# Kernel optimization log

Measured on AMD Instinct MI355X. Metric: run time of the kernel, lower is better.

Reference implementation:

```python
"""Hybrid interleaved diffusion backbone: 4 layers alternating (A) grouped 2-D Fourier token mixing and (B) bidirectional multi-scale retention. Every branch is widened and SiLU-gated Mamba style, pre-RMSNorm'd and adaLN-modulated. Context tokens form an un-noised prefix that shares all layer weights.
Inputs: x (BATCH, SEQ, D_MODEL) latent tokens, c (BATCH, D_MODEL) conditioning vector,
ctx (BATCH, CTX_LEN, D_MODEL) context tokens, c_ctx (D_MODEL,) learned context modulation vector, plus per-layer weights.
Output: (BATCH, SEQ, D_MODEL) final-RMSNorm'd latent stream.
"""
import jax, jax.numpy as jnp
from jax import lax

D_MODEL = 1024
BATCH = 8
SEQ = 2048
DEPTH = 4

GRID_W = 64
CTX_LEN = 256
N_MIXERS = 2
EXPAND = 2
D_BRANCH = EXPAND * D_MODEL
FNET_GROUPS = 8
FNET_GROUP_DIM = D_BRANCH // FNET_GROUPS
RET_QK_DIM = 256
RET_HEADS = D_MODEL // RET_QK_DIM
RET_V_DIM = D_BRANCH // RET_HEADS
RET_CHUNK = 128
RET_IN_DIM = 2 * RET_HEADS * RET_QK_DIM + 2 * D_BRANCH
ROPE_BASE = 10000.0
EPS = 1e-6
N_FNET_LAYERS = (DEPTH + 1) // 2
N_RET_LAYERS = DEPTH // 2


def rmsnorm(x, g):
    xf = x.astype(jnp.float32)
    y = xf * lax.rsqrt(jnp.mean(xf * xf, axis=-1, keepdims=True) + EPS) * g.astype(jnp.float32)
    return y.astype(x.dtype)


def ada_params(cond, w, b):
    m = jax.nn.silu(cond) @ w + b
    return jnp.split(m, 3, axis=-1)


def fourier_mixer(h, w_in, w_out):
    b, l, _ = h.shape
    u, z = jnp.split(h @ w_in, 2, axis=-1)
    ug = u.astype(jnp.float32).reshape(b, l, FNET_GROUPS, FNET_GROUP_DIM)
    y = jnp.fft.fft2(ug, axes=(1, 3), norm='ortho').real
    y = y.reshape(b, l, D_BRANCH).astype(h.dtype)
    return (y * jax.nn.silu(z)) @ w_out


def axial_rope(t, row, col):
    half = t.shape[-1] // 2
    nf = half // 2
    freqs = ROPE_BASE ** (-jnp.arange(nf, dtype=jnp.float32) / nf)

    def rot(xp, pos):
        ang = pos[:, None] * freqs[None, :]
        cos = jnp.cos(ang)[None, :, None, :]
        sin = jnp.sin(ang)[None, :, None, :]
        x1, x2 = xp[..., :nf], xp[..., nf:]
        return jnp.concatenate([x1 * cos - x2 * sin, x1 * sin + x2 * cos], axis=-1)

    return jnp.concatenate([rot(t[..., :half], row), rot(t[..., half:], col)], axis=-1)


def ret_projections(h, w_in):
    b, l, _ = h.shape
    hq = RET_HEADS * RET_QK_DIM
    p = h @ w_in
    q, k, v, z = jnp.split(p, [hq, 2 * hq, 2 * hq + D_BRANCH], axis=-1)
    q = q.astype(jnp.float32).reshape(b, l, RET_HEADS, RET_QK_DIM)
    k = k.astype(jnp.float32).reshape(b, l, RET_HEADS, RET_QK_DIM) * (RET_QK_DIM ** -0.5)
    v = v.astype(jnp.float32).reshape(b, l, RET_HEADS, RET_V_DIM)
    return q, k, v, z


def chunk_retention(q, k, v, log_g, r0):
    b, h, l, _ = q.shape
    dv = v.shape[-1]
    n = l // RET_CHUNK
    idx = jnp.arange(RET_CHUNK, dtype=jnp.float32)
    diff = idx[:, None] - idx[None, :]
    dec_intra = jnp.where(diff[None] >= 0.0,
                          jnp.exp(jnp.maximum(diff, 0.0)[None] * log_g[:, None, None]), 0.0)
    dec_cross = jnp.exp((idx + 1.0)[None, :] * log_g[:, None])
    dec_state = jnp.exp((RET_CHUNK - 1.0 - idx)[None, :] * log_g[:, None])
    dec_chunk = jnp.exp(RET_CHUNK * log_g)[:, None, None]

    def to_chunks(t):
        return jnp.moveaxis(t.reshape(b, h, n, RET_CHUNK, t.shape[-1]), 2, 0)

    def step(r, qkv):
        qc, kc, vc = qkv
        s = jnp.einsum('bhjd,bhmd->bhjm', qc, kc) * dec_intra
        o = (jnp.einsum('bhjm,bhme->bhje', s, vc)
             + jnp.einsum('bhjd,bhde->bhje', qc, r) * dec_cross[..., None])
        r = dec_chunk * r + jnp.einsum('bhmd,bhme->bhde', kc * dec_state[..., None], vc)
        return r, o

    r, o = lax.scan(step, r0, (to_chunks(q), to_chunks(k), to_chunks(v)))
    o = jnp.moveaxis(o, 0, 2).reshape(b, h, l, dv)
    return o, r


def bi_retention(q, k, v, log_g_f, log_g_b, r0_f, r0_b):
    o_f, r_f = chunk_retention(q, k, v, log_g_f, r0_f)
    flip = lambda t: jnp.flip(t, axis=2)
    o_b, r_b = chunk_retention(flip(q), flip(k), flip(v), log_g_b, r0_b)
    return o_f + flip(o_b), r_f, r_b


def ret_output(o, z, w_out):
    b, h, l, dv = o.shape
    o = o * lax.rsqrt(jnp.mean(o * o, axis=-1, keepdims=True) + EPS)
    o = jnp.transpose(o, (0, 2, 1, 3)).reshape(b, l, h * dv).astype(z.dtype)
    return (o * jax.nn.silu(z)) @ w_out


def retention_mixer(h_lat, h_ctx, w_in, w_out, decay, row, col, need_ctx_out):
    log_g = jnp.log1p(-jnp.exp2(decay.astype(jnp.float32)))
    ql, kl, vl, zl = ret_projections(h_lat, w_in)
    qc, kc, vc, zc = ret_projections(h_ctx, w_in)
    ql = axial_rope(ql, row, col)
    kl = axial_rope(kl, row, col)
    tr = lambda t: jnp.transpose(t, (0, 2, 1, 3))
    b = h_lat.shape[0]
    zeros = jnp.zeros((b, RET_HEADS, RET_QK_DIM, RET_V_DIM), jnp.float32)
    oc, r_f, r_b = bi_retention(tr(qc), tr(kc), tr(vc), log_g[0], log_g[1], zeros, zeros)
    ol, _, _ = bi_retention(tr(ql), tr(kl), tr(vl), log_g[0], log_g[1], r_f, r_b)
    out_lat = ret_output(ol, zl, w_out)
    out_ctx = ret_output(oc, zc, w_out) if need_ctx_out else None
    return out_lat, out_ctx


def setup_inputs(seed: int = 0) -> dict:
    key = jax.random.key(seed)
    ks = jax.random.split(key, 16)
    f32 = jnp.float32
    nrm = lambda k, s: jax.random.normal(k, s, f32)
    return {
        'x': nrm(ks[0], (BATCH, SEQ, D_MODEL)),
        'c': nrm(ks[1], (BATCH, D_MODEL)),
        'ctx': nrm(ks[2], (BATCH, CTX_LEN, D_MODEL)),
        'c_ctx': nrm(ks[3], (D_MODEL,)),
        'norm_g': 1.0 + 0.02 * nrm(ks[4], (DEPTH, D_MODEL)),
        'ada_w': nrm(ks[5], (DEPTH, D_MODEL, 3 * D_MODEL)) * (0.5 * D_MODEL ** -0.5),
        'ada_b': 0.01 * nrm(ks[6], (DEPTH, 3 * D_MODEL)),
        'fnet_w_in': nrm(ks[7], (N_FNET_LAYERS, D_MODEL, 2 * D_BRANCH)) * D_MODEL ** -0.5,
        'fnet_w_out': nrm(ks[8], (N_FNET_LAYERS, D_BRANCH, D_MODEL)) * D_BRANCH ** -0.5,
        'ret_w_in': nrm(ks[9], (N_RET_LAYERS, D_MODEL, RET_IN_DIM)) * D_MODEL ** -0.5,
        'ret_w_out': nrm(ks[10], (N_RET_LAYERS, D_BRANCH, D_MODEL)) * D_BRANCH ** -0.5,
        'ret_decay': (-5.0 - jnp.arange(RET_HEADS, dtype=f32))[None, None, :]
                     + 0.1 * nrm(ks[11], (N_RET_LAYERS, 2, RET_HEADS)),
        'final_g': 1.0 + 0.02 * nrm(ks[12], (D_MODEL,)),
    }


def reference(x, c, ctx, c_ctx, norm_g, ada_w, ada_b, fnet_w_in, fnet_w_out,
              ret_w_in, ret_w_out, ret_decay, final_g):
    n_lat = x.shape[1]
    rows = n_lat // GRID_W
    pos = jnp.arange(rows * GRID_W)
    row = (pos // GRID_W).astype(jnp.float32)
    col = (pos % GRID_W).astype(jnp.float32)
    for i in range(DEPTH):
        last = i == DEPTH - 1
        sh_l, sc_l, gt_l = ada_params(c, ada_w[i], ada_b[i])
        sh_c, sc_c, gt_c = ada_params(c_ctx, ada_w[i], ada_b[i])
        hl = rmsnorm(x, norm_g[i]) * (1.0 + sc_l[:, None, :]) + sh_l[:, None, :]
        hc = rmsnorm(ctx, norm_g[i]) * (1.0 + sc_c) + sh_c
        j = i // N_MIXERS
        if i % N_MIXERS == 0:
            ol = fourier_mixer(hl, fnet_w_in[j], fnet_w_out[j])
            oc = None if last else fourier_mixer(hc, fnet_w_in[j], fnet_w_out[j])
        else:
            ol, oc = retention_mixer(hl, hc, ret_w_in[j], ret_w_out[j], ret_decay[j],
                                     row, col, not last)
        x = x + gt_l[:, None, :] * ol
        if not last:
            ctx = ctx + gt_c * oc
    return rmsnorm(x, final_g)
```

## Files before the change

kernel.hip:

```cpp
#include <hip/hip_runtime.h>
#include <cstdio>
#include <cstdint>

#ifndef MK_PER_PHASE_LAUNCH
#define MK_PER_PHASE_LAUNCH 0
#endif

#define LAS __attribute__((address_space(3)))
#define GAS __attribute__((address_space(1)))
typedef unsigned short bf16_t;
typedef short bf16x8 __attribute__((ext_vector_type(8)));
typedef float f32x4 __attribute__((ext_vector_type(4)));
typedef float f32x16 __attribute__((ext_vector_type(16)));
typedef unsigned u32x4 __attribute__((ext_vector_type(4)));
typedef unsigned u32x2 __attribute__((ext_vector_type(2)));

constexpr int DM = 1024, NB = 8, SEQ = 2048, CTXL = 256, DBR = 2048, NLAYER = 4;
constexpr int NLAT = NB * SEQ, NCTX = NB * CTXL, NTOK = NLAT + NCTX;
constexpr float EPS = 1e-6f;

constexpr size_t MiB = 1u << 20;
constexpr size_t KiB = 1024;
constexpr size_t WS_CTL = 0, CTL_ZERO_BYTES = 64 * KiB;
constexpr size_t WS_ADA = 256 * KiB;
constexpr size_t WS_TC = 768 * KiB;
constexpr size_t WS_ROPE = 1024 * KiB;
constexpr size_t WS_CS256 = 1088 * KiB;
constexpr size_t WS_RINV = 1344 * KiB;
constexpr size_t WS_XCTX = 2 * MiB;
constexpr size_t WS_W = 10 * MiB;
constexpr size_t WS_R = 26 * MiB;
constexpr size_t WS_H = WS_R;
constexpr size_t WS_Z = WS_R + 36 * MiB;
constexpr size_t WS_UTL = WS_R + 108 * MiB;
constexpr size_t WS_UTC = WS_R + 172 * MiB;
constexpr size_t WS_CS = WS_R + 180 * MiB;
constexpr size_t WS_Q = WS_R;
constexpr size_t WS_K = WS_R + 36 * MiB;
constexpr size_t WS_V = WS_R + 72 * MiB;
constexpr size_t WS_OF = WS_R + 144 * MiB;
constexpr size_t WS_SSP = WS_R + 216 * MiB;
constexpr size_t WS_SA = WS_W;
constexpr size_t WS_SB = WS_R + 219 * MiB;
constexpr size_t WS_END = 256 * MiB;
static_assert(WS_SSP + (size_t)NTOK * 32 * 4 <= WS_SB && WS_SB + 10 * MiB <= WS_END && WS_CS + 16 * MiB <= WS_END && WS_RINV + 288 * KiB <= WS_XCTX, "ws map");

constexpr int LDS_BYTES = 147456;
constexpr int RING_BYTES = 131072;
constexpr int SC_V_OFF = 0;
constexpr int SC_RT_OFF = 16384;
constexpr int SC_K_OFF = 16384 + 33792;
constexpr int MISC_OFF = 145408;
static_assert(SC_K_OFF + 65536 <= MISC_OFF && MISC_OFF + 512 <= LDS_BYTES, "lds map");

__device__ __forceinline__ unsigned f2bf(float f) { unsigned u = __builtin_bit_cast(unsigned, f); return (u + 0x7fffu + ((u >> 16) & 1u)) >> 16; }
__device__ __forceinline__ unsigned pk2(float lo, float hi) { return f2bf(lo) | (f2bf(hi) << 16); }
__device__ __forceinline__ float bflo(unsigned w) { return __builtin_bit_cast(float, w << 16); }
__device__ __forceinline__ float bfhi(unsigned w) { return __builtin_bit_cast(float, w & 0xffff0000u); }
__device__ __forceinline__ float bf1(bf16_t h) { return __builtin_bit_cast(float, (unsigned)h << 16); }
__device__ __forceinline__ float silu_f(float x) { return x * __builtin_amdgcn_rcpf(1.f + __expf(-x)); }
__device__ __forceinline__ float shx(float v, int o, int lane) { return __builtin_bit_cast(float, __builtin_amdgcn_ds_bpermute((lane ^ o) << 2, __builtin_bit_cast(int, v))); }
__device__ __forceinline__ float wave_sum(float v, int lane) {
#pragma unroll
    for (int o = 1; o < 64; o <<= 1) v += shx(v, o, lane);
    return v;
}

namespace pg8 {
constexpr int BM = 256, BK = 64, HALF = 128, HTB = HALF * BK * 2, STAGE_BYTES = 8 * HTB, NXCD = 8, WGM = 8;
__host__ __device__ __forceinline__ int lds_byte(int r, int c) { const int st = (r >> 4) * 2 + (c >> 5), rr = r & 15, cc = c & 31, ob = rr * 64 + cc * 2; return st * 1024 + (ob ^ (((ob >> 9) & 1) << 5)); }
__host__ __device__ __forceinline__ void stage_rc(int b, int& R, int& C) { const int st = b / 1024, sb = b % 1024, swz = sb ^ (((sb >> 9) & 1) << 5); R = (st >> 1) * 16 + swz / 64; C = (st & 1) * 32 + (swz % 64) / 2; }
__host__ __device__ __forceinline__ int perm32(int rho) { const int n = rho >> 4, i = rho & 15; return 8 * (i >> 2) + 4 * n + (i & 3); }
struct Unit { int pm, pn; };
struct Gemm { const bf16_t* A; const bf16_t* Bt; int lda, ldb, K; };
struct TileOrder {
    int nM, nN, nwg, G, c;
    __device__ void init(int nM_, int nN_, int G_, int c_) { nM = nM_; nN = nN_; nwg = nM * nN; G = G_; c = c_; }
    __device__ bool next(int i, Unit& u) const {
        const long L = (long)i * G + c; if (L >= nwg) return false;
        int wgid = (int)L; { const int q = nwg / NXCD, r = nwg % NXCD, xcd = wgid % NXCD, off = wgid / NXCD; wgid = (xcd < r ? xcd * (q + 1) : r * (q + 1) + (xcd - r) * q) + off; }
        const int nig = WGM * nN, gid = wgid / nig, fm = gid * WGM, gsz = (nM - fm) < WGM ? (nM - fm) : WGM;
        u.pm = fm + ((wgid % nig) % gsz); u.pn = (wgid % nig) / gsz; return true;
    }
};
__device__ __forceinline__ unsigned cvt_pk_bf16(float lo, float hi) { unsigned r; asm volatile("v_cvt_pk_bf16_f32 %0, %1, %2" : "=v"(r) : "v"(lo), "v"(hi)); return r; }

template <class Epi, class Sched, bool ALIGN_EPI = true, bool SP2 = true>
__device__ __forceinline__ void gemm_phase(LAS unsigned char* lds, int wv, const Gemm g, const Sched& S, const Epi& E) {
    int tid; { int l_; asm volatile("v_mbcnt_lo_u32_b32 %0, -1, 0\n\tv_mbcnt_hi_u32_b32 %0, -1, %0" : "=v"(l_)); tid = wv * 64 + l_; }
    const int wid = __builtin_amdgcn_readfirstlane(tid >> 6), lane = tid & 63, wr = wid >> 2, wc = wid & 3, fr = lane & 15, fq = lane >> 4;
    const int K = g.K, nt = K / BK;
    unsigned voffA[2], voffB[2];
#pragma unroll
    for (int i = 0; i < 2; ++i) { int R, C; stage_rc(tid * 16 + i * 8192, R, C); const int Rb = Epi::PERM ? ((R & ~31) + perm32(R & 31)) : R;
        voffA[i] = (unsigned)(R * g.lda + C) * 2u; voffB[i] = (unsigned)(Rb * g.ldb + C) * 2u; }
    const size_t kstep = (size_t)(BK * 2);
    const size_t hstepA = (size_t)HALF * g.lda * 2, hstepB = (size_t)HALF * g.ldb * 2;
    const size_t tstepA = 2 * hstepA, tstepB = 2 * hstepB;
    const unsigned ldsw = (unsigned)wid * 1024u;
    const int aoff = lds_byte(wr * 64 + fr, fq * 8), boff = lds_byte(wc * 32 + fr, fq * 8);
#define PG8_SA(b, h) (((b) * 2 + (h)) * HTB)
#define PG8_SB(b, h) ((4 + (b) * 2 + (h)) * HTB)
#define PG8_STAGE(bufoff, gbase, voff) do { _Pragma("unroll") for (int _i = 0; _i < 2; ++_i) \
        __builtin_amdgcn_global_load_lds((const unsigned*)((const char*)(gbase) + (voff)[_i]), (LAS unsigned*)(lds + (bufoff) + ldsw + _i * 8192), 16, 0, 0); } while (0)
#define PG8_LDA(dst, b, h) do { _Pragma("unroll") for (int m = 0; m < 4; ++m) _Pragma("unroll") for (int k = 0; k < 2; ++k) dst[m][k] = *(const LAS bf16x8*)(lds + PG8_SA(b, h) + aoff + m * 2048 + k * 1024); } while (0)
#define PG8_LDB(dst, b, h) do { _Pragma("unroll") for (int n = 0; n < 2; ++n) _Pragma("unroll") for (int k = 0; k < 2; ++k) dst[n][k] = *(const LAS bf16x8*)(lds + PG8_SB(b, h) + boff + n * 2048 + k * 1024); } while (0)
#define PG8_MMA(ai, bj, At, Bt) do { __builtin_amdgcn_s_setprio(1); _Pragma("unroll") for (int m = 0; m < 4; ++m) _Pragma("unroll") for (int n = 0; n < 2; ++n) _Pragma("unroll") for (int k = 0; k < 2; ++k) \
        acc[ai][bj][m][n] = __builtin_amdgcn_mfma_f32_16x16x32_bf16(Bt[n][k], At[m][k], acc[ai][bj][m][n], 0, 0, 0); __builtin_amdgcn_s_setprio(0); } while (0)
#define PG8_WAIT_V(n) asm volatile("s_waitcnt vmcnt(" #n ")" ::: "memory")
#define PG8_WAIT_L(n) asm volatile("s_waitcnt lgkmcnt(" #n ")" ::: "memory")
#define PG8_BAR __builtin_amdgcn_s_barrier()
#define PG8_SCHED __builtin_amdgcn_sched_barrier(0)
    Unit cur, nxt; int ui = 0;
    if (!S.next(0, cur)) return;
    f32x4 acc[2][2][4][2];
#pragma unroll
    for (int a = 0; a < 2; ++a)
#pragma unroll
        for (int b = 0; b < 2; ++b)
#pragma unroll
            for (int m = 0; m < 4; ++m)
#pragma unroll
                for (int n = 0; n < 2; ++n) acc[a][b][m][n] = (f32x4){0.f, 0.f, 0.f, 0.f};
    bf16x8 At[4][2], B0[2][2], B1[2][2];
    const char* cA = (const char*)g.A + (size_t)cur.pm * tstepA; const char* cB = (const char*)g.Bt + (size_t)cur.pn * tstepB;
    if constexpr (SP2) {
        PG8_STAGE(PG8_SB(0, 0), cB, voffB); PG8_STAGE(PG8_SB(0, 1), cB + hstepB, voffB); PG8_STAGE(PG8_SA(0, 0), cA, voffA); PG8_STAGE(PG8_SA(0, 1), cA + hstepA, voffA);
        if (wr == 1) PG8_BAR;
        PG8_WAIT_V(2); PG8_BAR;
        PG8_STAGE(PG8_SB(1, 0), cB + kstep, voffB); PG8_STAGE(PG8_SA(1, 0), cA + kstep, voffA); PG8_STAGE(PG8_SB(1, 1), cB + hstepB + kstep, voffB);
        PG8_WAIT_V(6); PG8_BAR;
    } else {
        PG8_STAGE(PG8_SB(0, 0), cB, voffB); PG8_STAGE(PG8_SA(0, 0), cA, voffA); PG8_STAGE(PG8_SB(0, 1), cB + hstepB, voffB); PG8_STAGE(PG8_SA(0, 1), cA + hstepA, voffA);
        if (wr == 1) PG8_BAR;
        PG8_WAIT_V(4); PG8_BAR;
        PG8_STAGE(PG8_SB(1, 0), cB + kstep, voffB); PG8_STAGE(PG8_SA(1, 0), cA + kstep, voffA); PG8_STAGE(PG8_SB(1, 1), cB + hstepB + kstep, voffB);
        PG8_WAIT_V(6); PG8_BAR;
    }
    for (;;) {
        const bool has_next = S.next(ui + 1, nxt);
        const char* nA = has_next ? (const char*)g.A + (size_t)nxt.pm * tstepA : cA; const char* nB = has_next ? (const char*)g.Bt + (size_t)nxt.pn * tstepB : cB;
        for (int t = 0; t < nt; t += 2) {
            const bool last = (t == nt - 2);
            const char* a1 = cA + (size_t)(t + 1) * kstep;
            const char* a2 = last ? nA : cA + (size_t)(t + 2) * kstep; const char* b2 = last ? nB : cB + (size_t)(t + 2) * kstep;
            const char* a3 = a2 + kstep; const char* b3 = b2 + kstep;
            if constexpr (SP2) {
            PG8_LDB(B0, 0, 0); PG8_LDB(B1, 0, 1); PG8_SCHED; PG8_LDA(At, 0, 0); PG8_STAGE(PG8_SA(1, 1), a1 + hstepA, voffA);
            PG8_WAIT_V(8); PG8_WAIT_L(0); PG8_BAR; PG8_MMA(0, 0, At, B0); PG8_MMA(0, 1, At, B1); PG8_BAR; PG8_SCHED;
            PG8_LDA(At, 0, 1); PG8_STAGE(PG8_SB(0, 0), b2, voffB); PG8_STAGE(PG8_SB(0, 1), b2 + hstepB, voffB); PG8_STAGE(PG8_SA(0, 0), a2, voffA);
            PG8_WAIT_V(8); PG8_WAIT_L(0); PG8_BAR; PG8_MMA(1, 0, At, B0); PG8_MMA(1, 1, At, B1); PG8_BAR; PG8_SCHED;
            PG8_LDB(B0, 1, 0); PG8_LDB(B1, 1, 1); PG8_SCHED; PG8_LDA(At, 1, 0); PG8_STAGE(PG8_SA(0, 1), a2 + hstepA, voffA);
            PG8_WAIT_V(8); PG8_WAIT_L(0); PG8_BAR; PG8_MMA(0, 0, At, B0); PG8_MMA(0, 1, At, B1); PG8_BAR; PG8_SCHED;
            PG8_LDA(At, 1, 1); PG8_STAGE(PG8_SB(1, 0), b3, voffB); PG8_STAGE(PG8_SB(1, 1), b3 + hstepB, voffB); PG8_STAGE(PG8_SA(1, 0), a3, voffA);
            PG8_WAIT_V(8); PG8_WAIT_L(0); PG8_BAR; PG8_MMA(1, 0, At, B0); PG8_MMA(1, 1, At, B1); PG8_BAR; PG8_SCHED;
            } else {
            PG8_LDB(B0, 0, 0); PG8_SCHED; PG8_LDA(At, 0, 0); PG8_STAGE(PG8_SA(1, 1), a1 + hstepA, voffA);
            PG8_WAIT_L(8); PG8_BAR; PG8_WAIT_L(0); PG8_MMA(0, 0, At, B0); PG8_BAR; PG8_SCHED;
            PG8_LDB(B1, 0, 1); PG8_STAGE(PG8_SB(0, 0), b2, voffB);
            PG8_BAR; PG8_WAIT_L(0); PG8_MMA(0, 1, At, B1); PG8_BAR;
            PG8_LDA(At, 0, 1); PG8_STAGE(PG8_SA(0, 0), a2, voffA);
            PG8_BAR; PG8_WAIT_L(0); PG8_MMA(1, 0, At, B0); PG8_BAR; PG8_SCHED;
            PG8_STAGE(PG8_SB(0, 1), b2 + hstepB, voffB);
            PG8_WAIT_V(6); PG8_BAR; PG8_MMA(1, 1, At, B1); PG8_BAR;
            PG8_LDB(B0, 1, 0); PG8_SCHED; PG8_LDA(At, 1, 0); PG8_STAGE(PG8_SA(0, 1), a2 + hstepA, voffA);
            PG8_WAIT_L(8); PG8_BAR; PG8_WAIT_L(0); PG8_MMA(0, 0, At, B0); PG8_BAR; PG8_SCHED;
            PG8_LDB(B1, 1, 1); PG8_STAGE(PG8_SB(1, 0), b3, voffB);
            PG8_BAR; PG8_WAIT_L(0); PG8_MMA(0, 1, At, B1); PG8_BAR;
            PG8_LDA(At, 1, 1); PG8_STAGE(PG8_SA(1, 0), a3, voffA);
            PG8_BAR; PG8_WAIT_L(0); PG8_MMA(1, 0, At, B0); PG8_BAR; PG8_SCHED;
            PG8_STAGE(PG8_SB(1, 1), b3 + hstepB, voffB);
            PG8_WAIT_V(6); PG8_BAR; PG8_MMA(1, 1, At, B1); PG8_BAR;
            }
        }
        if constexpr (ALIGN_EPI) { if (wr == 0) PG8_BAR; }
        E(acc, cur, wr, wc, fr, fq);
        if (!has_next) break;
#pragma unroll
        for (int a = 0; a < 2; ++a)
#pragma unroll
            for (int b = 0; b < 2; ++b)
#pragma unroll
                for (int m = 0; m < 4; ++m)
#pragma unroll
                    for (int n = 0; n < 2; ++n) acc[a][b][m][n] = (f32x4){0.f, 0.f, 0.f, 0.f};
        cur = nxt; cA = nA; cB = nB; ++ui;
        if constexpr (ALIGN_EPI) { if (wr == 1) PG8_BAR; }
    }
    PG8_WAIT_V(0);
    if constexpr (!ALIGN_EPI) { if (wr == 0) PG8_BAR; }
    PG8_BAR;
#undef PG8_SA
#undef PG8_SB
#undef PG8_STAGE
#undef PG8_LDA
#undef PG8_LDB
#undef PG8_MMA
#undef PG8_WAIT_V
#undef PG8_WAIT_L
#undef PG8_BAR
#undef PG8_SCHED
}
}
using pg8::cvt_pk_bf16;
typedef const f32x4 (&AccRef)[2][2][4][2];

struct EpiSilu {
    static constexpr bool PERM = true;
    bf16_t* O; int ldc;
    __device__ __forceinline__ void operator()(AccRef acc, const pg8::Unit& u, int wr, int wc, int fr, int fq) const {
        const int row0 = u.pm * 256 + wr * 64 + fr, col0 = u.pn * 256 + wc * 32 + 8 * fq;
#pragma unroll
        for (int ai = 0; ai < 2; ++ai)
#pragma unroll
            for (int m = 0; m < 4; ++m) { bf16_t* rowp = O + (size_t)(row0 + ai * 128 + m * 16) * ldc + col0;
#pragma unroll
                for (int bj = 0; bj < 2; ++bj) { const f32x4 v0 = acc[ai][bj][m][0], v1 = acc[ai][bj][m][1]; u32x4 w;
                    w.x = cvt_pk_bf16(silu_f(v0[0]), silu_f(v0[1])); w.y = cvt_pk_bf16(silu_f(v0[2]), silu_f(v0[3]));
                    w.z = cvt_pk_bf16(silu_f(v1[0]), silu_f(v1[1])); w.w = cvt_pk_bf16(silu_f(v1[2]), silu_f(v1[3]));
                    *(u32x4*)(rowp + bj * 128) = w; } }
    }
};
struct EpiUT {
    static constexpr bool PERM = true;
    bf16_t* UTl; bf16_t* UTc;
    __device__ __forceinline__ void operator()(AccRef acc, const pg8::Unit& u, int wr, int wc, int fr, int fq) const {
        const int feat0 = u.pm * 256 + wr * 64 + fr; bf16_t* base; int L;
        if (u.pn < 64) { const int b = u.pn >> 3, l0 = (u.pn & 7) * 256; base = UTl + (size_t)b * 2048 * 2048 + l0; L = 2048; }
        else { const int b = u.pn - 64; base = UTc + (size_t)b * 2048 * 256; L = 256; }
        const int col0 = wc * 32 + 8 * fq;
#pragma unroll
        for (int ai = 0; ai < 2; ++ai)
#pragma unroll
            for (int m = 0; m < 4; ++m) { bf16_t* rowp = base + (size_t)(feat0 + ai * 128 + m * 16) * L + col0;
#pragma unroll
                for (int bj = 0; bj < 2; ++bj) { const f32x4 v0 = acc[ai][bj][m][0], v1 = acc[ai][bj][m][1]; u32x4 w;
                    w.x = cvt_pk_bf16(v0[0], v0[1]); w.y = cvt_pk_bf16(v0[2], v0[3]); w.z = cvt_pk_bf16(v1[0], v1[1]); w.w = cvt_pk_bf16(v1[2], v1[3]);
                    *(u32x4*)(rowp + bj * 128) = w; } }
    }
};
__device__ __forceinline__ void dft_row_out(bf16_t* zrow, int mi0, const float (&d)[8], const float (&mr)[8]) {
    const u32x4 zd = *(const u32x4*)(zrow + mi0); const u32x4 zm = *(const u32x4*)(zrow + 248 - mi0);
    u32x4 o; o.x = cvt_pk_bf16(d[0] * bflo(zd.x), d[1] * bfhi(zd.x)); o.y = cvt_pk_bf16(d[2] * bflo(zd.y), d[3] * bfhi(zd.y));
    o.z = cvt_pk_bf16(d[4] * bflo(zd.z), d[5] * bfhi(zd.z)); o.w = cvt_pk_bf16(d[6] * bflo(zd.w), d[7] * bfhi(zd.w));
    *(u32x4*)(zrow + mi0) = o;
    bf16_t* mp = zrow + 248 - mi0;
    mp[1] = (bf16_t)f2bf(mr[7] * bfhi(zm.x));
    *(unsigned*)(mp + 2) = cvt_pk_bf16(mr[6] * bflo(zm.y), mr[5] * bfhi(zm.y));
    u32x2 w; w.x = cvt_pk_bf16(mr[4] * bflo(zm.z), mr[3] * bfhi(zm.z)); w.y = cvt_pk_bf16(mr[2] * bflo(zm.w), mr[1] * bfhi(zm.w));
    *(u32x2*)(mp + 4) = w;
    if (mi0 >= 8) mp[8] = (bf16_t)f2bf(mr[0] * bf1(mp[8]));
}
template <bool FOLD> struct EpiDft {
    static constexpr bool PERM = true;
    bf16_t* Z; int L; int tok_base; const float* AH;
    __device__ __forceinline__ void operator()(AccRef acc, const pg8::Unit& u, int wr, int wc, int fr, int fq) const {
        const int b = u.pn >> 3, g = u.pn & 7, k0 = u.pm * 128 + wr * 64 + fr, mi0 = wc * 32 + 8 * fq;
        f32x4 ah[2] = {(f32x4){0.f, 0.f, 0.f, 0.f}, (f32x4){0.f, 0.f, 0.f, 0.f}}; float ahn = 0.f;
        if (FOLD) { const float* ap = AH + (size_t)b * 2048 + g * 256; ah[0] = *(const f32x4*)(ap + mi0) * 0.022097087f; ah[1] = *(const f32x4*)(ap + mi0 + 4) * 0.022097087f; ahn = ap[128] * 0.022097087f; }
#pragma unroll
        for (int m = 0; m < 4; ++m) {
            const int k = k0 + 16 * m; bf16_t* zrow = Z + (size_t)(tok_base + b * L + k) * 2048 + g * 256;
            bf16_t* zmir = Z + (size_t)(tok_base + b * L + (L - k)) * 2048 + g * 256;
            const float sg = (k & 1) ? -1.f : 1.f;
            float dm[8], sm[8];
#pragma unroll
            for (int n = 0; n < 2; ++n) { f32x4 P = acc[0][0][m][n]; const f32x4 Q = acc[1][1][m][n]; if (FOLD) P = P + ah[n] * sg;
#pragma unroll
                for (int e = 0; e < 4; ++e) { dm[4 * n + e] = P[e] - Q[e]; sm[4 * n + e] = P[e] + Q[e]; }
                if (n == 0 && mi0 == 0) { dm[0] = P[0]; sm[0] = P[0]; } }
            dft_row_out(zrow, mi0, dm, sm);
            if (FOLD && k >= 1) dft_row_out(zmir, mi0, sm, dm);
            if (wc == 0 && fq == 0) { const float yn = acc[0][1][m][0][0] + (FOLD ? ahn * sg : 0.f);
                zrow[128] = (bf16_t)f2bf(yn * bf1(zrow[128]));
                if (FOLD && k >= 1) zmir[128] = (bf16_t)f2bf(yn * bf1(zmir[128])); }
            asm volatile("" ::: "memory");
        }
    }
};
struct EpiResid {
    static constexpr bool PERM = false;
    const float* xin_lat; const float* xin_ctx; float* xout_lat; float* xout_ctx; const float* gate;
    __device__ __forceinline__ void operator()(AccRef acc, const pg8::Unit& u, int wr, int wc, int fr, int fq) const {
        const int row0 = u.pm * 256 + wr * 64 + fr, col0 = u.pn * 256 + wc * 32 + 4 * fq;
        const bool lat = u.pm < 64; const int r = lat ? (u.pm >> 3) : 8;
        const float* xi = lat ? xin_lat : xin_ctx - (size_t)NLAT * DM; float* xo = lat ? xout_lat : xout_ctx - (size_t)NLAT * DM;
        const float* gp = gate + r * 3072 + col0;
        f32x4 gv[2][2];
#pragma unroll
        for (int bj = 0; bj < 2; ++bj)
#pragma unroll
            for (int n = 0; n < 2; ++n) gv[bj][n] = *(const f32x4*)(gp + bj * 128 + n * 16);
#pragma unroll
        for (int ai = 0; ai < 2; ++ai)
#pragma unroll
            for (int m = 0; m < 4; ++m) { const size_t off = (size_t)(row0 + ai * 128 + m * 16) * DM + col0;
#pragma unroll
                for (int bj = 0; bj < 2; ++bj)
#pragma unroll
                    for (int n = 0; n < 2; ++n) { const f32x4 xv = *(const f32x4*)(xi + off + bj * 128 + n * 16);
                        *(f32x4*)(xo + off + bj * 128 + n * 16) = xv + gv[bj][n] * acc[ai][bj][m][n]; }
                asm volatile("" ::: "memory"); }
    }
};
struct EpiQKV {
    static constexpr bool PERM = true;
    bf16_t* Q; bf16_t* K; bf16_t* V; const float* rcos; const float* rsin;
    __device__ __forceinline__ void operator()(AccRef acc, const pg8::Unit& u, int wr, int wc, int fr, int fq) const {
        const int row0 = u.pm * 256 + wr * 64 + fr, c0 = wc * 32 + 8 * fq;
        if (u.pn >= 8) {
#pragma unroll
            for (int ai = 0; ai < 2; ++ai)
#pragma unroll
                for (int m = 0; m < 4; ++m) { bf16_t* rowp = V + (size_t)(row0 + ai * 128 + m * 16) * 2048 + (u.pn - 8) * 256 + c0;
#pragma unroll
                    for (int bj = 0; bj < 2; ++bj) { const f32x4 v0 = acc[ai][bj][m][0], v1 = acc[ai][bj][m][1]; u32x4 w;
                        w.x = cvt_pk_bf16(v0[0], v0[1]); w.y = cvt_pk_bf16(v0[2], v0[3]); w.z = cvt_pk_bf16(v1[0], v1[1]); w.w = cvt_pk_bf16(v1[2], v1[3]);
                        *(u32x4*)(rowp + bj * 128) = w; } }
            return;
        }
        const bool isk = u.pn >= 4, lat = u.pm < 64; const int h = u.pn & 3; bf16_t* dst = isk ? K : Q; const float sc = isk ? 0.0625f : 1.0f;
        const int i0 = 16 * wc + 4 * fq;
#pragma unroll
        for (int ai = 0; ai < 2; ++ai)
#pragma unroll
            for (int m = 0; m < 4; ++m) { const int row = row0 + ai * 128 + m * 16, l = row & 2047; bf16_t* rowp = dst + (size_t)row * 1024 + h * 256 + c0;
#pragma unroll
                for (int bj = 0; bj < 2; ++bj) { f32x4 x1 = acc[ai][bj][m][0], x2 = acc[ai][bj][m][1];
                    if (lat) { const int pos = bj == 0 ? (l >> 6) : (l & 63); const f32x4 cv = *(const f32x4*)(rcos + pos * 64 + i0), sv = *(const f32x4*)(rsin + pos * 64 + i0);
                        const f32x4 o1 = x1 * cv - x2 * sv, o2 = x1 * sv + x2 * cv; x1 = o1; x2 = o2; }
                    x1 = x1 * sc; x2 = x2 * sc; u32x4 w;
                    w.x = cvt_pk_bf16(x1[0], x1[1]); w.y = cvt_pk_bf16(x1[2], x1[3]); w.z = cvt_pk_bf16(x2[0], x2[1]); w.w = cvt_pk_bf16(x2[2], x2[3]);
                    *(u32x4*)(rowp + bj * 128) = w; } }
    }
};
struct EpiZGate {
    static constexpr bool PERM = true;
    const bf16_t* O; const float* rinv; bf16_t* AO;
    __device__ __forceinline__ void operator()(AccRef acc, const pg8::Unit& u, int wr, int wc, int fr, int fq) const {
        const int row0 = u.pm * 256 + wr * 64 + fr, col0 = u.pn * 256 + wc * 32 + 8 * fq, head = u.pn >> 1;
#pragma unroll
        for (int ai = 0; ai < 2; ++ai)
#pragma unroll
            for (int m = 0; m < 4; ++m) { const int row = row0 + ai * 128 + m * 16; const float rv = rinv[row * 4 + head];
#pragma unroll
                for (int bj = 0; bj < 2; ++bj) { const size_t off = (size_t)row * 2048 + col0 + bj * 128; const u32x4 o = *(const u32x4*)(O + off);
                    const f32x4 v0 = acc[ai][bj][m][0], v1 = acc[ai][bj][m][1]; u32x4 w;
                    w.x = cvt_pk_bf16(bflo(o.x) * rv * silu_f(v0[0]), bfhi(o.x) * rv * silu_f(v0[1])); w.y = cvt_pk_bf16(bflo(o.y) * rv * silu_f(v0[2]), bfhi(o.y) * rv * silu_f(v0[3]));
                    w.z = cvt_pk_bf16(bflo(o.z) * rv * silu_f(v1[0]), bfhi(o.z) * rv * silu_f(v1[1])); w.w = cvt_pk_bf16(bflo(o.w) * rv * silu_f(v1[2]), bfhi(o.w) * rv * silu_f(v1[3]));
                    *(u32x4*)(AO + off) = w; } }
    }
};

#define XB_TMO      128
#define XB_XCNT(j)  (256  + 64 * (j))
#define XB_XSUB(j)  (1280 + 64 * (j))
#define XB_XGEN(j)  (2304 + 64 * (j))
#define XB_TOP      3328
#define XB_TOPGEN   3392
#define XCD_BAR_WORDS 3456
#define XB_SPIN_CAP (1u << 18)
__device__ __forceinline__ unsigned xb_ld(unsigned* p)              { return __hip_atomic_load(p, __ATOMIC_RELAXED, __HIP_MEMORY_SCOPE_AGENT); }
__device__ __forceinline__ unsigned xb_add(unsigned* p, unsigned v) { return __hip_atomic_fetch_add(p, v, __ATOMIC_RELAXED, __HIP_MEMORY_SCOPE_AGENT); }
__device__ __forceinline__ unsigned xb_xcc_id() { return (unsigned)__builtin_amdgcn_s_getreg((3 << 11) | 20) & 0xFu; }
#define XB_SPIN(cond, bar) do { unsigned _sp = 0; while (cond) { __builtin_amdgcn_s_sleep(1); \
    if ((++_sp & 255u) == 0u) { if (xb_ld(&(bar)[XB_TMO])) break; if (_sp > XB_SPIN_CAP) { atomicAdd(&(bar)[XB_TMO], 1u); break; } } } } while (0)
struct XcdBarrier { unsigned* bar; unsigned x; volatile LAS unsigned* st; };
__device__ __forceinline__ XcdBarrier xcd_barrier_post(unsigned* bar, volatile LAS unsigned* st) {
    XcdBarrier b; b.bar = bar; b.x = xb_xcc_id(); b.st = st;
    if (threadIdx.x == 0) (void)xb_add(&bar[XB_XCNT(b.x)], 1u);
    return b;
}
__device__ __forceinline__ void xcd_barrier_complete(unsigned* bar, unsigned x, unsigned& nloc, unsigned& nx) {
    const unsigned G = gridDim.x * gridDim.y * gridDim.z;
    unsigned sum, cnt, mine, sp = 0u;
    for (;;) {
        sum = 0u; cnt = 0u; mine = 0u;
#pragma unroll
        for (unsigned j = 0; j < 16; ++j) { const unsigned c = xb_ld(&bar[XB_XCNT(j)]); sum += c; cnt += (c > 0u) ? 1u : 0u; mine = (j == x) ? c : mine; }
        if (sum == G) break;
        __builtin_amdgcn_s_sleep(1);
        if ((++sp & 255u) == 0u) { if (xb_ld(&bar[XB_TMO])) break; if (sp > XB_SPIN_CAP) { atomicAdd(&bar[XB_TMO], 1u); break; } }
    }
    nloc = mine > 0u ? mine : 1u; nx = cnt > 0u ? cnt : 1u;
}
__device__ __forceinline__ void xcd_barrier(const XcdBarrier& b) {
    asm volatile("s_waitcnt vmcnt(0)" ::: "memory");
    __syncthreads();
    if (threadIdx.x == 0) {
        unsigned* bar = b.bar;
        __builtin_amdgcn_s_waitcnt(0);
        unsigned nloc = b.st[0], nx = b.st[1];
        if (nloc == 0u) { xcd_barrier_complete(bar, b.x, nloc, nx); b.st[0] = nloc; b.st[1] = nx; }
        const unsigned old = xb_add(&bar[XB_XSUB(b.x)], 1u);
        const unsigned gen = old / nloc;
        if (old + 1u == (gen + 1u) * nloc) {
            __builtin_amdgcn_fence(__ATOMIC_RELEASE, "agent");
            asm volatile("s_waitcnt vmcnt(0)" ::: "memory");
            const unsigned og = xb_add(&bar[XB_TOP], 1u);
            const unsigned tg = og / nx;
            if (og + 1u == (tg + 1u) * nx) xb_add(&bar[XB_TOPGEN], 1u);
            else XB_SPIN(xb_ld(&bar[XB_TOPGEN]) == tg, bar);
            __builtin_amdgcn_fence(__ATOMIC_ACQUIRE, "agent");
            xb_add(&bar[XB_XGEN(b.x)], 1u);
            asm volatile("s_waitcnt vmcnt(0)" ::: "memory");
        } else {
            XB_SPIN(xb_ld(&bar[XB_XGEN(b.x)]) == gen, bar);
            __builtin_amdgcn_fence(__ATOMIC_ACQUIRE, "agent");
            asm volatile("s_waitcnt vmcnt(0)" ::: "memory");
        }
    }
    __syncthreads();
}

struct Args { const float* in[13]; float* out; unsigned char* ws; int ph_lo, ph_hi, pad0, pad1; };
struct Frame {
    LAS unsigned char* lds;
    int vcu, G, wv;
    unsigned char* ws;
};
__device__ __forceinline__ int lane_id() { int l; asm volatile("v_mbcnt_lo_u32_b32 %0, -1, 0\n\tv_mbcnt_hi_u32_b32 %0, -1, %0" : "=v"(l)); return l; }
__device__ __forceinline__ unsigned char* launder_ptr(unsigned char* p) {
    unsigned lo = (unsigned)(unsigned long long)p, hi = (unsigned)((unsigned long long)p >> 32);
    asm volatile("" : "+s"(lo), "+s"(hi));
    return (unsigned char*)(((unsigned long long)hi << 32) | lo);
}
#define PHASE_IDS() int tid = F.wv * 64 + lane_id(); asm volatile("" : "+v"(tid)); const int lane = tid & 63, wave = __builtin_amdgcn_readfirstlane(tid >> 6); (void)lane; (void)wave; \
    unsigned char* ws = launder_ptr(F.ws); (void)ws
#define LDS_WAIT() asm volatile("s_waitcnt lgkmcnt(0)" ::: "memory")

__device__ __forceinline__ int qk_pos(int d) { const int half = d >> 7, n = (d >> 6) & 1, i = d & 63; return 128 * half + 8 * (i >> 2) + 4 * n + (i & 3); }
template <int MODE>
__device__ __forceinline__ void transpose_item(const float* W, int K, int N, int n_begin, bf16_t* WT, LAS float* scr, int item, int nblk, int lane) {
    const int kb = item / nblk, nb = item % nblk, k0 = 64 * kb, n0 = n_begin + 32 * nb;
#pragma unroll 8
    for (int i = 0; i < 32; ++i) { const int kk = 2 * i + (lane >> 5); scr[kk * 33 + (lane & 31)] = W[(size_t)(k0 + kk) * N + n0 + (lane & 31)]; }
    LDS_WAIT(); asm volatile("" ::: "memory");
    const int c = lane & 7;
#pragma unroll
    for (int j = 0; j < 4; ++j) { const int n = (lane >> 3) + 8 * j; const LAS float* s = scr + (8 * c) * 33 + n;
        u32x4 o; o.x = pk2(s[0 * 33], s[1 * 33]); o.y = pk2(s[2 * 33], s[3 * 33]); o.z = pk2(s[4 * 33], s[5 * 33]); o.w = pk2(s[6 * 33], s[7 * 33]);
        int nn = n0 + n - n_begin;
        if (MODE == 1) { const int na = n0 + n; nn = (na < 2048) ? ((na & ~255) + qk_pos(na & 255)) : na; }
        *(u32x4*)(WT + (size_t)nn * K + k0 + 8 * c) = o; }
    LDS_WAIT(); asm volatile("" ::: "memory");
}
__device__ __forceinline__ void fold_task(const float* Win  , const float* TC, bf16_t* WfT, int t, int lane) {
    const int g = t >> 8, p0 = ((t >> 5) & 7) * 32, kk0 = (t & 31) * 32, s = lane >> 5, li = lane & 31;
    f32x16 acc;
#pragma unroll
    for (int i = 0; i < 16; ++i) acc[i] = 0.f;
    const float* wrow = Win + (size_t)(kk0 + li) * 4096 + g * 256 + 4 * s;
    const float* tcol = TC + p0 + li;
#pragma unroll 4
    for (int tp = 0; tp < 32; ++tp) {
        const f32x4 wv = *(const f32x4*)(wrow + 8 * tp);
#pragma unroll
        for (int uu = 0; uu < 4; ++uu) { const float a = tcol[(8 * tp + 4 * s + uu) * 256]; acc = __builtin_amdgcn_mfma_f32_32x32x2f32(a, wv[uu], acc, 0, 0, 0); }
    }
#pragma unroll
    for (int i = 0; i < 16; ++i) { const int row = (i & 3) + 8 * (i >> 2) + 4 * s; WfT[(size_t)(g * 256 + p0 + row) * 1024 + kk0 + li] = (bf16_t)f2bf(acc[i]); }
}

__device__ __forceinline__ void p0_phase(Frame& F, const Args& a) {
    PHASE_IDS();
    float* ADA = (float*)(ws + WS_ADA);
    const float* c = a.in[1]; const float* cctx = a.in[3]; const float* ada_w = a.in[5]; const float* ada_b = a.in[6];
    LAS float* sl = (LAS float*)F.lds;
    LAS float* part = (LAS float*)(F.lds + 36864);
    bool loaded = false;
#ifndef DBG_P0
#define DBG_P0 3
#endif
    if (DBG_P0 & 1)
    for (int u = F.vcu; u < 192; u += F.G) {
        if (!loaded) { for (int idx = tid; idx < 9 * 1024; idx += 512) { const int r = idx >> 10, k = idx & 1023; const float x = r < 8 ? c[r * 1024 + k] : cctx[k]; sl[idx] = x / (1.f + expf(-x)); } loaded = true; }
        __syncthreads();
        const int i = u / 48, n0 = (u % 48) * 64;
        float acc[9];
#pragma unroll
        for (int r = 0; r < 9; ++r) acc[r] = 0.f;
        const float* wp = ada_w + ((size_t)i * 1024 + wave * 128) * 3072 + n0 + lane;
#pragma unroll 8
        for (int kk = 0; kk < 128; ++kk) { const float wv = wp[(size_t)kk * 3072]; const int k = wave * 128 + kk;
#pragma unroll
            for (int r = 0; r < 9; ++r) acc[r] += sl[r * 1024 + k] * wv; }
#pragma unroll
        for (int r = 0; r < 9; ++r) part[(wave * 9 + r) * 64 + lane] = acc[r];
        __syncthreads();
        for (int idx = tid; idx < 576; idx += 512) { const int r = idx >> 6, l = idx & 63; float s = 0.f;
#pragma unroll
            for (int w = 0; w < 8; ++w) s += part[(w * 9 + r) * 64 + l];
            ADA[(i * 9 + r) * 3072 + n0 + l] = s + ada_b[i * 3072 + n0 + l]; }
    }
    if (!(DBG_P0 & 2)) return;
    const int gt = F.vcu * 512 + tid, NT = F.G * 512;
    float* TC = (float*)(ws + WS_TC);
    for (int idx = gt; idx < 65536; idx += NT) { const int cc = idx >> 8, p = idx & 255; float v;
        if (p < 128) v = cospif((float)((p * cc) & 255) * (1.f / 128.f));
        else if (p == 128) v = (cc & 1) ? -1.f : 1.f;
        else v = sinpif((float)(((p - 128) * cc) & 255) * (1.f / 128.f));
        TC[idx] = v * 0.0625f; }
    float* RC = (float*)(ws + WS_ROPE); float* RS = RC + 4096;
    for (int idx = gt; idx < 4096; idx += NT) { const int pos = idx >> 6, i = idx & 63; const float freq = powf(10000.0f, -(float)i / 64.0f); const float ang = (float)pos * freq;
        RC[idx] = cosf(ang); RS[idx] = sinf(ang); }
    bf16_t* CS256 = (bf16_t*)(ws + WS_CS256);
    for (int idx = gt; idx < 512 * 256; idx += NT) { const int row = idx >> 8, l = idx & 255, kt = row >> 8, hf = (row >> 7) & 1, k = kt * 128 + (row & 127);
        const float x = (float)((k * l) & 255) * (1.f / 128.f); const float v = (hf ? sinpif(x) : cospif(x)) * 0.0625f; CS256[idx] = (bf16_t)f2bf(v); }
}

__device__ __forceinline__ void norm_row(const float* xrow, const float* ng, const float* adar  , bf16_t* orow, int lane) {
    const f32x4* xr = (const f32x4*)xrow + lane;
    f32x4 v[4]; float s = 0.f;
#pragma unroll
    for (int j = 0; j < 4; ++j) { v[j] = xr[64 * j]; s += (v[j].x * v[j].x + v[j].y * v[j].y) + (v[j].z * v[j].z + v[j].w * v[j].w); }
    const float rinv = rsqrtf(wave_sum(s, lane) * (1.f / DM) + EPS);
    unsigned long long* o8 = (unsigned long long*)orow + lane;
#pragma unroll
    for (int j = 0; j < 4; ++j) { const int col = 4 * lane + 256 * j; const f32x4 g = *(const f32x4*)(ng + col), sh = *(const f32x4*)(adar + col), sc = *(const f32x4*)(adar + 1024 + col);
        const f32x4 y = v[j] * rinv * g * (sc + 1.0f) + sh;
        o8[64 * j] = (unsigned long long)pk2(y.x, y.y) | ((unsigned long long)pk2(y.z, y.w) << 32); }
}
__device__ __forceinline__ void norm_rows(Frame& F, const Args& a, int layer, bf16_t* H) {
    PHASE_IDS();
    const float* xl = layer == 0 ? a.in[0] : a.out; const float* xc = layer == 0 ? a.in[2] : (const float*)(ws + WS_XCTX);
    const float* ng = a.in[4] + layer * DM; const float* ADA = (const float*)(ws + WS_ADA) + layer * 9 * 3072;
    const int gw = F.vcu * 8 + wave, NGW = F.G * 8;
    for (int m = gw; m < NTOK; m += NGW) {
        const bool lat = m < NLAT; const int r = lat ? (m >> 11) : 8;
        const float* xrow = lat ? xl + (size_t)m * DM : xc + (size_t)(m - NLAT) * DM;
        norm_row(xrow, ng, ADA + r * 3072, H + (size_t)m * DM, lane);
    }
}
__device__ __forceinline__ void n_phase(Frame& F, const Args& a, int layer) {
    PHASE_IDS();
    const bool fourier = (layer & 1) == 0; const int j = layer >> 1;
    norm_rows(F, a, layer, (bf16_t*)(ws + (fourier ? WS_H : WS_OF)));
    LAS float* scr = (LAS float*)(F.lds + wave * 16384);
    const int gw = F.vcu * 8 + wave, NGW = F.G * 8;
    bf16_t* W1 = (bf16_t*)(ws + WS_W);
    if (fourier) {
        const float* win = a.in[7] + (size_t)j * 1024 * 4096; const float* wout = a.in[8] + (size_t)j * 2048 * 1024;
        bf16_t* WfoT = W1 + (size_t)4096 * 1024;
        for (int t = gw; t < 2048; t += NGW) fold_task(win, (const float*)(ws + WS_TC), W1, t, lane);
        for (int it = gw; it < 16 * 64; it += NGW) transpose_item<0>(win, 1024, 4096, 2048, W1 + (size_t)2048 * 1024, scr, it, 64, lane);
        for (int it = gw; it < 32 * 32; it += NGW) transpose_item<0>(wout, 2048, 1024, 0, WfoT, scr, it, 32, lane);
        bf16_t* CS = (bf16_t*)(ws + WS_CS);
        const int gt = F.vcu * 512 + tid, NT = F.G * 512;
        for (int ch = gt; ch < 2048 * 128; ch += NT) { const int row = ch >> 7, l0 = (ch & 127) * 8, kt = row >> 8, hf = (row >> 7) & 1, k = kt * 128 + (row & 127);
            unsigned w[4];
#pragma unroll
            for (int e = 0; e < 4; ++e) { float v[2];
#pragma unroll
                for (int q = 0; q < 2; ++q) { const int l = l0 + 2 * e + q; const float x = (float)((k * l) & 2047) * (1.f / 1024.f); v[q] = (hf ? sinpif(x) : cospif(x)) * 0.022097087f; }
                w[e] = pk2(v[0], v[1]); }
            *(u32x4*)(CS + (size_t)row * 1024 + l0) = (u32x4){w[0], w[1], w[2], w[3]}; }
    } else {
        const float* win = a.in[9] + (size_t)j * 1024 * 6144; const float* wout = a.in[10] + (size_t)j * 2048 * 1024;
        bf16_t* WroT = W1 + (size_t)6144 * 1024;
        for (int it = gw; it < 16 * 192; it += NGW) transpose_item<1>(win, 1024, 6144, 0, W1, scr, it, 192, lane);
        for (int it = gw; it < 32 * 32; it += NGW) transpose_item<0>(wout, 2048, 1024, 0, WroT, scr, it, 32, lane);
    }
}

__device__ __forceinline__ void fold_phase(Frame& F) {
    PHASE_IDS();
    const bf16_t* UT = (const bf16_t*)(ws + WS_UTL); bf16_t* UTF = (bf16_t*)(ws + WS_H); float* AH = (float*)(ws + WS_RINV);
    LAS bf16_t* scr = (LAS bf16_t*)(F.lds + wave * 4096);
    const int gw = F.vcu * 8 + wave, NGW = F.G * 8;
    for (int row = gw; row < 8 * 2048; row += NGW) {
        const GAS u32x4* src = (const GAS u32x4*)(UT + (size_t)row * 2048);
        u32x4 v[4];
#pragma unroll
        for (int i = 0; i < 4; ++i) v[i] = src[lane + 64 * i];
#pragma unroll
        for (int i = 0; i < 4; ++i) *(LAS u32x4*)(scr + 8 * (lane + 64 * i)) = v[i];
        LDS_WAIT(); asm volatile("" ::: "memory");
        const float sg = ((row & 255) <= 128) ? 1.f : -1.f;
        const int l0 = 16 * lane; unsigned o[8];
#pragma unroll
        for (int i = 0; i < 8; ++i) { float y[2];
#pragma unroll
            for (int q = 0; q < 2; ++q) { const int l = l0 + 2 * i + q; const float a = bf1(scr[l]); const float m = (l == 0) ? 0.f : bf1(scr[2048 - (l == 0 ? 1 : l)]); y[q] = a + sg * m; }
            o[i] = pk2(y[0], y[1]); }
        GAS u32x4* dst = (GAS u32x4*)(UTF + (size_t)row * 1024 + l0);
        dst[0] = (u32x4){o[0], o[1], o[2], o[3]}; dst[1] = (u32x4){o[4], o[5], o[6], o[7]};
        if (lane == 0) AH[row] = bf1(scr[1024]);
        LDS_WAIT(); asm volatile("" ::: "memory");
    }
}
__device__ __forceinline__ void nyq_row_phase(Frame& F) {
    PHASE_IDS();
    const bf16_t* UTF = (const bf16_t*)(ws + WS_H); const float* AH = (const float*)(ws + WS_RINV); bf16_t* Z = (bf16_t*)(ws + WS_Z);
    const int gw = F.vcu * 8 + wave, NGW = F.G * 8;
    for (int t = gw; t < 64 * 129; t += NGW) {
        const int bg = t / 129, mt = t - bg * 129, b = bg >> 3, g = bg & 7; const int row = b * 2048 + g * 256 + mt;
        const GAS u32x4* src = (const GAS u32x4*)(UTF + (size_t)row * 1024);
        float s = 0.f;
#pragma unroll
        for (int i = 0; i < 2; ++i) { const u32x4 v = src[lane + 64 * i]; s += (bflo(v.x) - bfhi(v.x)) + (bflo(v.y) - bfhi(v.y)) + (bflo(v.z) - bfhi(v.z)) + (bflo(v.w) - bfhi(v.w)); }
        s = wave_sum(s, lane);
        const float y = (s + AH[row]) * 0.022097087f;
        bf16_t* zrow = Z + (size_t)(b * 2048 + 1024) * 2048 + g * 256;
        if (lane == 0) zrow[mt] = (bf16_t)f2bf(y * bf1(zrow[mt]));
        if (lane == 1 && mt >= 1 && mt <= 127) zrow[256 - mt] = (bf16_t)f2bf(y * bf1(zrow[256 - mt]));
    }
}
__device__ __forceinline__ bf16_t* s_chunk(unsigned char* ws, int h, int rc) {
    return rc < 64 ? (bf16_t*)(ws + WS_SA) + ((size_t)(h * 64 + rc) << 14) : (bf16_t*)(ws + WS_SB) + ((size_t)(h * 80 + rc - 64) << 14);
}
struct DiagOrder { int G, c; __device__ bool next(int i, pg8::Unit& u) const { const int L = i * G + c; if (L >= 72) return false; u.pm = L; u.pn = L; return true; } };
struct EpiS {
    static constexpr bool PERM = true;
    unsigned char* ws; int h;
    __device__ __forceinline__ void operator()(AccRef acc, const pg8::Unit& u, int wr, int wc, int fr, int fq) const {
#pragma unroll
        for (int ai = 0; ai < 2; ++ai) { bf16_t* sp = s_chunk(ws, h, 2 * u.pm + ai);
#pragma unroll
            for (int m = 0; m < 4; ++m) { const f32x4 v0 = acc[ai][ai][m][0], v1 = acc[ai][ai][m][1]; u32x4 w;
                w.x = cvt_pk_bf16(v0[0], v0[1]); w.y = cvt_pk_bf16(v0[2], v0[3]); w.z = cvt_pk_bf16(v1[0], v1[1]); w.w = cvt_pk_bf16(v1[2], v1[3]);
                *(u32x4*)(sp + (wr * 64 + m * 16 + fr) * 128 + wc * 32 + 8 * fq) = w; } }
    }
};
typedef short bf16x4 __attribute__((ext_vector_type(4)));
typedef short v4i16_t __attribute__((ext_vector_type(4)));
__device__ __forceinline__ bf16x8 ldtr2(const LAS unsigned char* p0, const LAS unsigned char* p1) {
    const bf16x4 lo = __builtin_bit_cast(bf16x4, __builtin_amdgcn_ds_read_tr16_b64_v4i16((LAS v4i16_t*)p0));
    const bf16x4 hi = __builtin_bit_cast(bf16x4, __builtin_amdgcn_ds_read_tr16_b64_v4i16((LAS v4i16_t*)p1));
    return __builtin_shufflevector(lo, hi, 0, 1, 2, 3, 4, 5, 6, 7);
}
__device__ __forceinline__ int blk_perm(int rb) { return (rb & ~3) | ((rb >> 1) & 1) | ((rb & 1) << 1); }
__device__ __forceinline__ int scan_t0(int dir, int b, int s) {
    return dir == 0 ? ((s < 2) ? (NLAT + b * CTXL + s * 128) : (b * SEQ + (s - 2) * 128)) : ((s < 2) ? (NLAT + b * CTXL + (1 - s) * 128) : (b * SEQ + (17 - s) * 128));
}
__device__ __forceinline__ int scan_rc(int dir, int b, int s) {
    return dir == 0 ? ((s < 2) ? (128 + b * 2 + s) : (b * 16 + (s - 2))) : ((s < 2) ? (128 + b * 2 + (1 - s)) : (b * 16 + (17 - s)));
}
__device__ __forceinline__ u32x4 ldg16(const void* ub, unsigned voff) { return *(const GAS u32x4*)((const GAS unsigned char*)ub + voff); }
__device__ __forceinline__ void scan_load_s(u32x4 (&sf)[4], unsigned char* ws, int h, int rc, int w, int r, int q) {
    const bf16_t* ub = s_chunk(ws, h, rc) + 16 * w * 128; const unsigned vo = (unsigned)(r * 128 + 8 * q) * 2u;
#pragma unroll
    for (int ks = 0; ks < 4; ++ks) sf[ks] = ldg16(ub, vo + 64u * ks);
}
__device__ __forceinline__ void scan_load_q(u32x4 (&qf)[8], const bf16_t* Qg, int h, int t0, int w, int r, int q) {
    const bf16_t* ub = Qg + (size_t)(t0 + 16 * w) * 1024 + h * 256; const unsigned vo = (unsigned)(r * 1024 + 8 * q) * 2u;
#pragma unroll
    for (int ks = 0; ks < 8; ++ks) qf[ks] = ldg16(ub, vo + 64u * ks);
}
__device__ __forceinline__ void scan_load_kv(u32x4 (&kr)[8], u32x4 (&vr)[2], const bf16_t* Kg, const bf16_t* Vg, int h, int sl, int t0, int w, int lane, int tid) {
    const bf16_t* kb = Kg + (size_t)t0 * 1024 + h * 256 + 32 * w; const unsigned ko = (unsigned)((lane >> 2) * 1024 + 8 * (lane & 3)) * 2u;
#pragma unroll
    for (int it = 0; it < 8; ++it) kr[it] = ldg16(kb + (size_t)it * 16 * 1024, ko);
    const bf16_t* vb = Vg + (size_t)t0 * 2048 + h * 512 + sl * 64; const unsigned vo = (unsigned)((tid >> 3) * 2048 + 8 * (tid & 7)) * 2u;
#pragma unroll
    for (int i = 0; i < 2; ++i) vr[i] = ldg16(vb + (size_t)i * 64 * 2048, vo);
}
template <int DIR>
__device__ __forceinline__ void scan_step(LAS unsigned char* lds, u32x4 (&sf)[4], u32x4 (&qf)[8], u32x4 (&kr)[8], u32x4 (&vr)[2], f32x4 (&Rb)[2][4], const float (&wm)[2], float rsc, float g128,
                                          int t0, int t0n, int rcn, unsigned char* ws, int h, int sl, int w, int lane, int tid, const bf16_t* Qg, const bf16_t* Kg, const bf16_t* Vg, bf16_t* OF, float* SSP) {
    const int r = lane & 15, q = lane >> 4;
    LAS unsigned char* VI = lds + SC_V_OFF; LAS unsigned char* RT = lds + SC_RT_OFF; LAS unsigned char* KI = lds + SC_K_OFF + w * 8192;
#pragma unroll
    for (int i = 0; i < 2; ++i) { const int m = (tid >> 3) + 64 * i, e0 = 8 * (tid & 7); const float sc = wm[i]; const u32x4 v = vr[i]; u32x4 o;
        o.x = cvt_pk_bf16(bflo(v.x) * sc, bfhi(v.x) * sc); o.y = cvt_pk_bf16(bflo(v.y) * sc, bfhi(v.y) * sc); o.z = cvt_pk_bf16(bflo(v.z) * sc, bfhi(v.z) * sc); o.w = cvt_pk_bf16(bflo(v.w) * sc, bfhi(v.w) * sc);
        *(LAS u32x4*)(VI + 128 * ((e0 >> 4) * 32 + blk_perm(m >> 2)) + (m & 3) * 32 + (e0 & 15) * 2) = o; }
#pragma unroll
    for (int it = 0; it < 8; ++it) { const int m = it * 16 + (lane >> 2), dc = lane & 3;
        *(LAS u32x4*)(KI + 128 * ((dc >> 1) * 32 + blk_perm(m >> 2)) + (m & 3) * 32 + (dc & 1) * 16) = kr[it]; }
    __syncthreads();
    scan_load_kv(kr, vr, Kg, Vg, h, sl, t0n, w, lane, tid);
    const int jl = 16 * w + r;
    f32x4 O[4];
#pragma unroll
    for (int eb = 0; eb < 4; ++eb) O[eb] = (f32x4){0.f, 0.f, 0.f, 0.f};
    const LAS unsigned char* rtb = RT + r * 528 + q * 16;
#pragma unroll
    for (int ks = 0; ks < 8; ++ks) { const bf16x8 qv = __builtin_bit_cast(bf16x8, qf[ks]);
#pragma unroll
        for (int eb = 0; eb < 4; ++eb) { const bf16x8 av = *(const LAS bf16x8*)(rtb + (16 * eb * 528 + 64 * ks));
            O[eb] = __builtin_amdgcn_mfma_f32_16x16x32_bf16(av, qv, O[eb], 0, 0, 0); } }
    scan_load_q(qf, Qg, h, t0n, w, r, q);
    const int lofs = 128 * (4 * (q >> 1) + (q & 1)) + 8 * r;
    const LAS unsigned char* vtb = VI + lofs; const LAS unsigned char* ktb = KI + lofs;
#pragma unroll
    for (int ks = 0; ks < 4; ++ks) {
        bf16x8 vb[4], ka[2];
#pragma unroll
        for (int eb = 0; eb < 4; ++eb) vb[eb] = ldtr2(vtb + 128 * (eb * 32 + 8 * ks), vtb + 128 * (eb * 32 + 8 * ks + 2));
#pragma unroll
        for (int db = 0; db < 2; ++db) ka[db] = ldtr2(ktb + 128 * (db * 32 + 8 * ks), ktb + 128 * (db * 32 + 8 * ks + 2));
        bf16x8 sfm;
        { unsigned wd[4] = {sf[ks].x, sf[ks].y, sf[ks].z, sf[ks].w};
#pragma unroll
          for (int i = 0; i < 4; ++i) { const int m0 = 32 * ks + 8 * q + 2 * i; const bool k0 = DIR == 0 ? (m0 <= jl) : (m0 >= jl), k1 = DIR == 0 ? (m0 + 1 <= jl) : (m0 + 1 >= jl);
              wd[i] &= (k0 ? 0xffffu : 0u) | (k1 ? 0xffff0000u : 0u); }
          sfm = __builtin_bit_cast(bf16x8, (u32x4){wd[0], wd[1], wd[2], wd[3]}); }
#pragma unroll
        for (int eb = 0; eb < 4; ++eb) O[eb] = __builtin_amdgcn_mfma_f32_16x16x32_bf16(vb[eb], sfm, O[eb], 0, 0, 0);
#pragma unroll
        for (int db = 0; db < 2; ++db)
#pragma unroll
            for (int eb = 0; eb < 4; ++eb) Rb[db][eb] = __builtin_amdgcn_mfma_f32_16x16x32_bf16(ka[db], vb[eb], Rb[db][eb], 0, 0, 0);
    }
    scan_load_s(sf, ws, h, rcn, w, r, q);
    {
        GAS unsigned char* ob = (GAS unsigned char*)(OF + (size_t)(t0 + 16 * w) * 2048 + h * 512 + sl * 64); const unsigned oo = (unsigned)(r * 2048 + 4 * q) * 2u; float ss = 0.f;
#pragma unroll
        for (int eb = 0; eb < 4; ++eb) { f32x4 v = O[eb] * rsc; GAS bf16_t* op = (GAS bf16_t*)(ob + oo) ;
            if (DIR == 1) { const u32x2 pv = *(const GAS u32x2*)(op + 16 * eb); v[0] += bflo(pv.x); v[1] += bfhi(pv.x); v[2] += bflo(pv.y); v[3] += bfhi(pv.y);
                ss += (v[0] * v[0] + v[1] * v[1]) + (v[2] * v[2] + v[3] * v[3]); }
            u32x2 o; o.x = cvt_pk_bf16(v[0], v[1]); o.y = cvt_pk_bf16(v[2], v[3]); *(GAS u32x2*)(op + 16 * eb) = o; }
        if (DIR == 1) { ss += shx(ss, 16, lane); ss += shx(ss, 32, lane); if (q == 0) *(GAS float*)((GAS unsigned char*)(SSP + (size_t)(t0 + 16 * w) * 32 + h * 8 + sl) + (unsigned)r * 128u) = ss; }
    }
#pragma unroll
    for (int db = 0; db < 2; ++db)
#pragma unroll
        for (int eb = 0; eb < 4; ++eb) Rb[db][eb] = Rb[db][eb] * g128;
    __syncthreads();
#pragma unroll
    for (int db = 0; db < 2; ++db)
#pragma unroll
        for (int eb = 0; eb < 4; ++eb) { u32x2 o; o.x = cvt_pk_bf16(Rb[db][eb][0], Rb[db][eb][1]); o.y = cvt_pk_bf16(Rb[db][eb][2], Rb[db][eb][3]);
            *(LAS u32x2*)(RT + (16 * eb + r) * 528 + (32 * w + 16 * db + 4 * q) * 2) = o; }
}
template <int DIR>
__device__ __forceinline__ void scan_unit(Frame& F, int tid, unsigned char* ws, int b, int h, int sl, float lg, const bf16_t* Qg, const bf16_t* Kg, const bf16_t* Vg, bf16_t* OF, float* SSP) {
    const int lane = tid & 63, w = __builtin_amdgcn_readfirstlane(tid >> 6), r = lane & 15, q = lane >> 4;
    const float g128 = __expf(128.f * lg);
    float wm[2];
#pragma unroll
    for (int i = 0; i < 2; ++i) { const int m = (tid >> 3) + 64 * i; wm[i] = __expf(lg * (float)(DIR == 0 ? 127 - m : m)); }
    const int jl = 16 * w + r; const float rsc = __expf(lg * (float)(DIR == 0 ? jl - 127 : -jl));
    f32x4 Rb[2][4];
#pragma unroll
    for (int db = 0; db < 2; ++db)
#pragma unroll
        for (int eb = 0; eb < 4; ++eb) Rb[db][eb] = (f32x4){0.f, 0.f, 0.f, 0.f};
    {
        LAS unsigned char* RT = F.lds + SC_RT_OFF;
#pragma unroll
        for (int db = 0; db < 2; ++db)
#pragma unroll
            for (int eb = 0; eb < 4; ++eb) *(LAS u32x2*)(RT + (16 * eb + r) * 528 + (32 * w + 16 * db + 4 * q) * 2) = (u32x2){0u, 0u};
    }
    u32x4 sf[4], qf[8], kr[8], vr[2];
    scan_load_s(sf, ws, h, scan_rc(DIR, b, 0), w, r, q);
    scan_load_q(qf, Qg, h, scan_t0(DIR, b, 0), w, r, q);
    scan_load_kv(kr, vr, Kg, Vg, h, sl, scan_t0(DIR, b, 0), w, lane, tid);
    for (int s = 0; s < 18; ++s) {
        const int sn = (s + 1 < 18) ? s + 1 : 17;
        scan_step<DIR>(F.lds, sf, qf, kr, vr, Rb, wm, rsc, g128, scan_t0(DIR, b, s), scan_t0(DIR, b, sn), scan_rc(DIR, b, sn), ws, h, sl, w, lane, tid, Qg, Kg, Vg, OF, SSP);
    }
    __syncthreads();
}
__device__ __forceinline__ void scan_phase(Frame& F, const Args& a, int layer, int dir) {
    PHASE_IDS();
    const int j = layer >> 1; const float* dec = a.in[11] + j * 8 + dir * 4;
    for (int u = F.vcu; u < 256; u += F.G) {
        const int b = u >> 5, h = (u >> 3) & 3, sl = u & 7;
        const float lg = log1pf(-exp2f(dec[h]));
        if (dir == 0) scan_unit<0>(F, tid, ws, b, h, sl, lg, (const bf16_t*)(ws + WS_Q), (const bf16_t*)(ws + WS_K), (const bf16_t*)(ws + WS_V), (bf16_t*)(ws + WS_OF), (float*)(ws + WS_SSP));
        else scan_unit<1>(F, tid, ws, b, h, sl, lg, (const bf16_t*)(ws + WS_Q), (const bf16_t*)(ws + WS_K), (const bf16_t*)(ws + WS_V), (bf16_t*)(ws + WS_OF), (float*)(ws + WS_SSP));
    }
}
__device__ __forceinline__ void n2_phase(Frame& F, const Args& a, int layer) {
    PHASE_IDS();
    norm_rows(F, a, layer, (bf16_t*)(ws + WS_Q));
    const float* SSP = (const float*)(ws + WS_SSP); float* RINV = (float*)(ws + WS_RINV);
    const int gt = F.vcu * 512 + tid, NT = F.G * 512;
    for (int idx = gt; idx < NTOK * 4; idx += NT) { const f32x4 p0 = *(const f32x4*)(SSP + (size_t)idx * 8), p1 = *(const f32x4*)(SSP + (size_t)idx * 8 + 4);
        const float ss = ((p0.x + p0.y) + (p0.z + p0.w)) + ((p1.x + p1.y) + (p1.z + p1.w)); RINV[idx] = rsqrtf(ss * (1.f / 512.f) + EPS); }
}
__device__ __forceinline__ void final_phase(Frame& F, const Args& a) {
    PHASE_IDS();
    const float* fg = a.in[12]; const int gw = F.vcu * 8 + wave, NGW = F.G * 8;
    for (int m = gw; m < NLAT; m += NGW) {
        f32x4* xr = (f32x4*)(a.out + (size_t)m * DM) + lane;
        f32x4 v[4]; float s = 0.f;
#pragma unroll
        for (int jj = 0; jj < 4; ++jj) { v[jj] = xr[64 * jj]; s += (v[jj].x * v[jj].x + v[jj].y * v[jj].y) + (v[jj].z * v[jj].z + v[jj].w * v[jj].w); }
        const float rinv = rsqrtf(wave_sum(s, lane) * (1.f / DM) + EPS);
#pragma unroll
        for (int jj = 0; jj < 4; ++jj) { const f32x4 g = *(const f32x4*)(fg + 4 * lane + 256 * jj); xr[64 * jj] = v[jj] * rinv * g; }
    }
}

constexpr int N_PHASES = 34;
__global__ void __launch_bounds__(512, 2) trunk_fwd(Args args) {
    extern __shared__ __attribute__((aligned(16))) unsigned char lds_raw[];
    Frame F;
    F.lds = (LAS unsigned char*)lds_raw;
    F.G = gridDim.x; F.wv = __builtin_amdgcn_readfirstlane((int)threadIdx.x >> 6); { const int bx = blockIdx.x; F.vcu = (F.G % 8 == 0) ? (bx % 8) * (F.G / 8) + bx / 8 : bx; }
    F.ws = args.ws;
    volatile LAS unsigned* MISC = (volatile LAS unsigned*)(F.lds + MISC_OFF);
    for (int u = threadIdx.x; u < 128; u += 512) MISC[u] = 0u;
    __syncthreads();
    const int lo = args.ph_lo, hi = args.ph_hi;
    XcdBarrier bar; bar.bar = (unsigned*)(args.ws + WS_CTL) + 4096; bar.x = 0; bar.st = nullptr;
    const bool multi = (hi - lo) > 1;
    if (multi) bar = xcd_barrier_post((unsigned*)(args.ws + WS_CTL) + 4096, MISC + 8);
#ifndef KINDS
#define KINDS 0xFFFF
#endif
#define KON(b) (((KINDS) >> (b)) & 1)
#ifndef REPK
#define REPK 0
#endif
#define NREP(b) ((((REPK) >> (b)) & 1) ? 2 : 1)
#define IN(k) (lo <= (k) && (k) < hi)
#define SEAM(k) do { if (multi && (k) + 1 < hi) xcd_barrier(bar); } while (0)
    const int bx = (int)blockIdx.x, G = F.G;
    if (KON(0) && IN(0)) { p0_phase(F, args); SEAM(0); }
    for (int layer = 0; layer < NLAYER; ++layer) {
        const int pb = 1 + 8 * layer; const bool fourier = (layer & 1) == 0;
        unsigned char* ws = launder_ptr(args.ws);
        const float* ADAg = (const float*)(ws + WS_ADA) + layer * 9 * 3072 + 2048;
        const float* xin_lat = layer == 0 ? args.in[0] : args.out; const float* xin_ctx = layer == 0 ? args.in[2] : (const float*)(ws + WS_XCTX);
        const EpiResid ER{xin_lat, xin_ctx, args.out, (float*)(ws + WS_XCTX), ADAg};
        if (KON(1) && IN(pb)) { for (int rep = 0; rep < NREP(1); ++rep) { n_phase(F, args, layer); SEAM(pb); } }
        if (fourier) {
            bf16_t* W1 = (bf16_t*)(ws + WS_W);
            if (KON(2) && IN(pb + 1)) for (int rep = 0; rep < NREP(2); ++rep) {
                { pg8::Gemm g{(const bf16_t*)(ws + WS_H), W1 + (size_t)2048 * 1024, 1024, 1024, 1024}; pg8::TileOrder S; S.init(72, 8, G, bx);
                  EpiSilu E{(bf16_t*)(ws + WS_Z), 2048}; pg8::gemm_phase(F.lds, F.wv, g, S, E); }
                { pg8::Gemm g{W1, (const bf16_t*)(ws + WS_H), 1024, 1024, 1024}; pg8::TileOrder S; S.init(8, 72, G, (bx + 64) % G);
                  EpiUT E{(bf16_t*)(ws + WS_UTL), (bf16_t*)(ws + WS_UTC)}; pg8::gemm_phase(F.lds, F.wv, g, S, E); }
                SEAM(pb + 1);
            }
            if (KON(3) && IN(pb + 2)) {
                fold_phase(F);
                if (multi) xcd_barrier(bar);
                { pg8::Gemm g{(const bf16_t*)(ws + WS_CS), (const bf16_t*)(ws + WS_H), 1024, 1024, 1024}; pg8::TileOrder S; S.init(8, 64, G, bx);
                  EpiDft<true> E{(bf16_t*)(ws + WS_Z), 2048, 0, (const float*)(ws + WS_RINV)}; pg8::gemm_phase(F.lds, F.wv, g, S, E); }
                { pg8::Gemm g{(const bf16_t*)(ws + WS_CS256), (const bf16_t*)(ws + WS_UTC), 256, 256, 256}; pg8::TileOrder S; S.init(2, 64, G, bx);
                  EpiDft<false> E{(bf16_t*)(ws + WS_Z), 256, NLAT, nullptr}; pg8::gemm_phase(F.lds, F.wv, g, S, E); }
                nyq_row_phase(F);
                SEAM(pb + 2);
            }
            if (KON(4) && IN(pb + 3)) {
                pg8::Gemm g{(const bf16_t*)(ws + WS_Z), W1 + (size_t)4096 * 1024, 2048, 2048, 2048}; pg8::TileOrder S; S.init(72, 4, G, bx);
                pg8::gemm_phase(F.lds, F.wv, g, S, ER);
                SEAM(pb + 3);
            }
        } else {
            bf16_t* W1 = (bf16_t*)(ws + WS_W);
            if (KON(5) && IN(pb + 1)) for (int rep = 0; rep < NREP(5); ++rep) {
                pg8::Gemm g{(const bf16_t*)(ws + WS_OF), W1, 1024, 1024, 1024}; pg8::TileOrder S; S.init(72, 16, G, bx);
                EpiQKV E{(bf16_t*)(ws + WS_Q), (bf16_t*)(ws + WS_K), (bf16_t*)(ws + WS_V), (const float*)(ws + WS_ROPE), (const float*)(ws + WS_ROPE) + 4096};
                pg8::gemm_phase(F.lds, F.wv, g, S, E);
                SEAM(pb + 1);
            }
            if (KON(6) && IN(pb + 2)) {
                for (int h = 0; h < 4; ++h) { pg8::Gemm g{(const bf16_t*)(ws + WS_Q) + h * 256, (const bf16_t*)(ws + WS_K) + h * 256, 1024, 1024, 256}; DiagOrder S{G, (bx + 64 * h) % G};
                    EpiS E{ws, h}; pg8::gemm_phase(F.lds, F.wv, g, S, E); }
                if (multi) xcd_barrier(bar);
                for (int rep = 0; rep < NREP(6); ++rep) { scan_phase(F, args, layer, 0); SEAM(pb + 2); }
            }
            if (KON(6) && IN(pb + 3)) { scan_phase(F, args, layer, 1); SEAM(pb + 3); }
            if (KON(7) && IN(pb + 4)) for (int rep = 0; rep < NREP(7); ++rep) { n2_phase(F, args, layer); SEAM(pb + 4); }
            if (KON(8) && IN(pb + 5)) for (int rep = 0; rep < NREP(8); ++rep) {
                pg8::Gemm g{(const bf16_t*)(ws + WS_Q), W1 + (size_t)4096 * 1024, 1024, 1024, 1024}; pg8::TileOrder S; S.init(72, 8, G, bx);
                EpiZGate E{(const bf16_t*)(ws + WS_OF), (const float*)(ws + WS_RINV), (bf16_t*)(ws + WS_V)};
                pg8::gemm_phase(F.lds, F.wv, g, S, E);
                SEAM(pb + 5);
            }
            if (KON(9) && IN(pb + 6)) {
                pg8::Gemm g{(const bf16_t*)(ws + WS_V), W1 + (size_t)6144 * 1024, 2048, 2048, 2048}; pg8::TileOrder S; S.init(72, 4, G, bx);
                pg8::gemm_phase(F.lds, F.wv, g, S, ER);
                SEAM(pb + 6);
            }
        }
    }
    if (KON(10) && IN(33)) final_phase(F, args);
#undef IN
#undef SEAM
}

static bool phase_used(int p) {
    if (p == 0 || p == 33) return true;
    const int layer = (p - 1) / 8, k = (p - 1) % 8;
    return (layer & 1) == 0 ? (k <= 3) : (k <= 6);
}
extern "C" void kernel_launch(void* const* d_in, const int* in_sizes, int n_in, void* d_out, int out_size, void* d_ws, size_t ws_size, hipStream_t stream) {
    static int grid = 0;
    if (grid == 0) {
        if (n_in != 13 || out_size != NLAT * DM || ws_size < WS_END) { fprintf(stderr, "kernel_launch: unexpected problem (n_in %d, out %d, ws %zu)\n", n_in, out_size, ws_size); grid = -1; return; }
        int dev = 0, cus = 0;
        if (hipGetDevice(&dev) != hipSuccess || hipDeviceGetAttribute(&cus, hipDeviceAttributeMultiprocessorCount, dev) != hipSuccess) { grid = -1; return; }
        if (hipFuncSetAttribute((const void*)trunk_fwd, hipFuncAttributeMaxDynamicSharedMemorySize, LDS_BYTES) != hipSuccess) { fprintf(stderr, "kernel_launch: hipFuncSetAttribute failed\n"); grid = -1; return; }
        (void)hipGetLastError();
        grid = cus;
    }
    if (grid < 0) return;
    if (hipMemsetAsync((char*)d_ws + WS_CTL, 0, CTL_ZERO_BYTES, stream) != hipSuccess) return;
    Args a{};
    for (int i = 0; i < 13; ++i) a.in[i] = (const float*)d_in[i];
    a.out = (float*)d_out; a.ws = (unsigned char*)d_ws;
#if MK_PER_PHASE_LAUNCH
#ifndef DBG_MAXPH
#define DBG_MAXPH 99
#endif
    for (int p = 0; p < N_PHASES; ++p) { if (!phase_used(p)) continue; if (p > DBG_MAXPH && p != 33) continue; a.ph_lo = p; a.ph_hi = p + 1; hipLaunchKernelGGL(trunk_fwd, dim3(grid), dim3(512), LDS_BYTES, stream, a); }
#else
    a.ph_lo = 0; a.ph_hi = N_PHASES;
    hipLaunchKernelGGL(trunk_fwd, dim3(grid), dim3(512), LDS_BYTES, stream, a);
#endif
}
```

Before: 2.469 ms.

## Fuse Fourier fold into U-transpose GEMM via mirrored B loads; merge retention head GEMMs

The U-transpose GEMM now loads the second B half from mirrored rows (1024-l), so its epilogue can form the symmetric fold (a + sign*mirror) directly and write the folded UTF buffer plus the Nyquist term. This removes the separate fold_phase, its full read-and-write pass over the 2048-wide UT buffer, and one grid barrier. The four per-head diagonal Q·K^T GEMMs are merged into a single scheduled phase over 288 units, and the unused non-SP2 and non-aligned-epilogue GEMM variants are dropped. The mirrored addressing (with a fix-up for row 0) and the sign logic add correctness risk and a few extra VGPRs in the GEMM mainloop.

```diff
diff --git a/kernel.hip b/kernel.hip
--- a/kernel.hip
+++ b/kernel.hip
@@ -71,7 +71,7 @@
 __host__ __device__ __forceinline__ int lds_byte(int r, int c) { const int st = (r >> 4) * 2 + (c >> 5), rr = r & 15, cc = c & 31, ob = rr * 64 + cc * 2; return st * 1024 + (ob ^ (((ob >> 9) & 1) << 5)); }
 __host__ __device__ __forceinline__ void stage_rc(int b, int& R, int& C) { const int st = b / 1024, sb = b % 1024, swz = sb ^ (((sb >> 9) & 1) << 5); R = (st >> 1) * 16 + swz / 64; C = (st & 1) * 32 + (swz % 64) / 2; }
 __host__ __device__ __forceinline__ int perm32(int rho) { const int n = rho >> 4, i = rho & 15; return 8 * (i >> 2) + 4 * n + (i & 3); }
-struct Unit { int pm, pn; };
+struct Unit { int pm, pn, aux; };
 struct Gemm { const bf16_t* A; const bf16_t* Bt; int lda, ldb, K; };
 struct TileOrder {
     int nM, nN, nwg, G, c;
@@ -80,23 +80,26 @@
         const long L = (long)i * G + c; if (L >= nwg) return false;
         int wgid = (int)L; { const int q = nwg / NXCD, r = nwg % NXCD, xcd = wgid % NXCD, off = wgid / NXCD; wgid = (xcd < r ? xcd * (q + 1) : r * (q + 1) + (xcd - r) * q) + off; }
         const int nig = WGM * nN, gid = wgid / nig, fm = gid * WGM, gsz = (nM - fm) < WGM ? (nM - fm) : WGM;
-        u.pm = fm + ((wgid % nig) % gsz); u.pn = (wgid % nig) / gsz; return true;
-    }
+        u.pm = fm + ((wgid % nig) % gsz); u.pn = (wgid % nig) / gsz; u.aux = 0; return true;
+    }
+    __device__ __forceinline__ const char* a_ptr(const Gemm& g, const Unit& u) const { return (const char*)g.A + (size_t)u.pm * 256 * g.lda * 2; }
+    __device__ __forceinline__ const char* b_ptr(const Gemm& g, const Unit& u, int half) const { return (const char*)g.Bt + (size_t)(u.pn * 256 + 128 * half) * g.ldb * 2; }
+    __device__ __forceinline__ bool b_mirror(const Unit&) const { return false; }
+    __device__ __forceinline__ bool b_fix(const Unit&) const { return false; }
 };
 __device__ __forceinline__ unsigned cvt_pk_bf16(float lo, float hi) { unsigned r; asm volatile("v_cvt_pk_bf16_f32 %0, %1, %2" : "=v"(r) : "v"(lo), "v"(hi)); return r; }
 
-template <class Epi, class Sched, bool ALIGN_EPI = true, bool SP2 = true>
+template <class Epi, class Sched, bool MIRB = false>
 __device__ __forceinline__ void gemm_phase(LAS unsigned char* lds, int wv, const Gemm g, const Sched& S, const Epi& E) {
     int tid; { int l_; asm volatile("v_mbcnt_lo_u32_b32 %0, -1, 0\n\tv_mbcnt_hi_u32_b32 %0, -1, %0" : "=v"(l_)); tid = wv * 64 + l_; }
     const int wid = __builtin_amdgcn_readfirstlane(tid >> 6), lane = tid & 63, wr = wid >> 2, wc = wid & 3, fr = lane & 15, fq = lane >> 4;
     const int K = g.K, nt = K / BK;
-    unsigned voffA[2], voffB[2];
+    unsigned voffA[2], voffB[2], voffM[2], fixd[2];
 #pragma unroll
     for (int i = 0; i < 2; ++i) { int R, C; stage_rc(tid * 16 + i * 8192, R, C); const int Rb = Epi::PERM ? ((R & ~31) + perm32(R & 31)) : R;
-        voffA[i] = (unsigned)(R * g.lda + C) * 2u; voffB[i] = (unsigned)(Rb * g.ldb + C) * 2u; }
+        voffA[i] = (unsigned)(R * g.lda + C) * 2u; voffB[i] = (unsigned)(Rb * g.ldb + C) * 2u; voffM[i] = (unsigned)((1024 - Rb) * g.ldb + C) * 2u; fixd[i] = (Rb == 0) ? (unsigned)(1024 * g.ldb) * 2u : 0u; }
     const size_t kstep = (size_t)(BK * 2);
-    const size_t hstepA = (size_t)HALF * g.lda * 2, hstepB = (size_t)HALF * g.ldb * 2;
-    const size_t tstepA = 2 * hstepA, tstepB = 2 * hstepB;
+    const size_t hstepA = (size_t)HALF * g.lda * 2;
     const unsigned ldsw = (unsigned)wid * 1024u;
     const int aoff = lds_byte(wr * 64 + fr, fq * 8), boff = lds_byte(wc * 32 + fr, fq * 8);
 #define PG8_SA(b, h) (((b) * 2 + (h)) * HTB)
@@ -111,6 +114,7 @@
 #define PG8_WAIT_L(n) asm volatile("s_waitcnt lgkmcnt(" #n ")" ::: "memory")
 #define PG8_BAR __builtin_amdgcn_s_barrier()
 #define PG8_SCHED __builtin_amdgcn_sched_barrier(0)
+#define PG8_VB1(dst, u) do { if (MIRB && S.b_mirror(u)) { const bool fx_ = S.b_fix(u); dst[0] = voffM[0] - (fx_ ? fixd[0] : 0u); dst[1] = voffM[1] - (fx_ ? fixd[1] : 0u); } else { dst[0] = voffB[0]; dst[1] = voffB[1]; } } while (0)
     Unit cur, nxt; int ui = 0;
     if (!S.next(0, cur)) return;
     f32x4 acc[2][2][4][2];
@@ -123,58 +127,34 @@
 #pragma unroll
                 for (int n = 0; n < 2; ++n) acc[a][b][m][n] = (f32x4){0.f, 0.f, 0.f, 0.f};
     bf16x8 At[4][2], B0[2][2], B1[2][2];
-    const char* cA = (const char*)g.A + (size_t)cur.pm * tstepA; const char* cB = (const char*)g.Bt + (size_t)cur.pn * tstepB;
-    if constexpr (SP2) {
-        PG8_STAGE(PG8_SB(0, 0), cB, voffB); PG8_STAGE(PG8_SB(0, 1), cB + hstepB, voffB); PG8_STAGE(PG8_SA(0, 0), cA, voffA); PG8_STAGE(PG8_SA(0, 1), cA + hstepA, voffA);
-        if (wr == 1) PG8_BAR;
-        PG8_WAIT_V(2); PG8_BAR;
-        PG8_STAGE(PG8_SB(1, 0), cB + kstep, voffB); PG8_STAGE(PG8_SA(1, 0), cA + kstep, voffA); PG8_STAGE(PG8_SB(1, 1), cB + hstepB + kstep, voffB);
-        PG8_WAIT_V(6); PG8_BAR;
-    } else {
-        PG8_STAGE(PG8_SB(0, 0), cB, voffB); PG8_STAGE(PG8_SA(0, 0), cA, voffA); PG8_STAGE(PG8_SB(0, 1), cB + hstepB, voffB); PG8_STAGE(PG8_SA(0, 1), cA + hstepA, voffA);
-        if (wr == 1) PG8_BAR;
-        PG8_WAIT_V(4); PG8_BAR;
-        PG8_STAGE(PG8_SB(1, 0), cB + kstep, voffB); PG8_STAGE(PG8_SA(1, 0), cA + kstep, voffA); PG8_STAGE(PG8_SB(1, 1), cB + hstepB + kstep, voffB);
-        PG8_WAIT_V(6); PG8_BAR;
-    }
+    const char* cA = S.a_ptr(g, cur); const char* cB0 = S.b_ptr(g, cur, 0); const char* cB1 = S.b_ptr(g, cur, 1);
+    unsigned vc1[2]; PG8_VB1(vc1, cur);
+    PG8_STAGE(PG8_SB(0, 0), cB0, voffB); PG8_STAGE(PG8_SB(0, 1), cB1, vc1); PG8_STAGE(PG8_SA(0, 0), cA, voffA); PG8_STAGE(PG8_SA(0, 1), cA + hstepA, voffA);
+    if (wr == 1) PG8_BAR;
+    PG8_WAIT_V(2); PG8_BAR;
+    PG8_STAGE(PG8_SB(1, 0), cB0 + kstep, voffB); PG8_STAGE(PG8_SA(1, 0), cA + kstep, voffA); PG8_STAGE(PG8_SB(1, 1), cB1 + kstep, vc1);
+    PG8_WAIT_V(6); PG8_BAR;
     for (;;) {
         const bool has_next = S.next(ui + 1, nxt);
-        const char* nA = has_next ? (const char*)g.A + (size_t)nxt.pm * tstepA : cA; const char* nB = has_next ? (const char*)g.Bt + (size_t)nxt.pn * tstepB : cB;
+        const char* nA = cA; const char* nB0 = cB0; const char* nB1 = cB1; unsigned vn1[2] = {vc1[0], vc1[1]};
+        if (has_next) { nA = S.a_ptr(g, nxt); nB0 = S.b_ptr(g, nxt, 0); nB1 = S.b_ptr(g, nxt, 1); PG8_VB1(vn1, nxt); }
         for (int t = 0; t < nt; t += 2) {
             const bool last = (t == nt - 2);
             const char* a1 = cA + (size_t)(t + 1) * kstep;
-            const char* a2 = last ? nA : cA + (size_t)(t + 2) * kstep; const char* b2 = last ? nB : cB + (size_t)(t + 2) * kstep;
-            const char* a3 = a2 + kstep; const char* b3 = b2 + kstep;
-            if constexpr (SP2) {
+            const char* a2 = last ? nA : cA + (size_t)(t + 2) * kstep; const char* b20 = last ? nB0 : cB0 + (size_t)(t + 2) * kstep; const char* b21 = last ? nB1 : cB1 + (size_t)(t + 2) * kstep;
+            const char* a3 = a2 + kstep; const char* b30 = b20 + kstep; const char* b31 = b21 + kstep;
+            unsigned v21[2]; v21[0] = (MIRB && last) ? vn1[0] : vc1[0]; v21[1] = (MIRB && last) ? vn1[1] : vc1[1];
             PG8_LDB(B0, 0, 0); PG8_LDB(B1, 0, 1); PG8_SCHED; PG8_LDA(At, 0, 0); PG8_STAGE(PG8_SA(1, 1), a1 + hstepA, voffA);
             PG8_WAIT_V(8); PG8_WAIT_L(0); PG8_BAR; PG8_MMA(0, 0, At, B0); PG8_MMA(0, 1, At, B1); PG8_BAR; PG8_SCHED;
-            PG8_LDA(At, 0, 1); PG8_STAGE(PG8_SB(0, 0), b2, voffB); PG8_STAGE(PG8_SB(0, 1), b2 + hstepB, voffB); PG8_STAGE(PG8_SA(0, 0), a2, voffA);
+            PG8_LDA(At, 0, 1); PG8_STAGE(PG8_SB(0, 0), b20, voffB); PG8_STAGE(PG8_SB(0, 1), b21, v21); PG8_STAGE(PG8_SA(0, 0), a2, voffA);
             PG8_WAIT_V(8); PG8_WAIT_L(0); PG8_BAR; PG8_MMA(1, 0, At, B0); PG8_MMA(1, 1, At, B1); PG8_BAR; PG8_SCHED;
             PG8_LDB(B0, 1, 0); PG8_LDB(B1, 1, 1); PG8_SCHED; PG8_LDA(At, 1, 0); PG8_STAGE(PG8_SA(0, 1), a2 + hstepA, voffA);
             PG8_WAIT_V(8); PG8_WAIT_L(0); PG8_BAR; PG8_MMA(0, 0, At, B0); PG8_MMA(0, 1, At, B1); PG8_BAR; PG8_SCHED;
-            PG8_LDA(At, 1, 1); PG8_STAGE(PG8_SB(1, 0), b3, voffB); PG8_STAGE(PG8_SB(1, 1), b3 + hstepB, voffB); PG8_STAGE(PG8_SA(1, 0), a3, voffA);
+            PG8_LDA(At, 1, 1); PG8_STAGE(PG8_SB(1, 0), b30, voffB); PG8_STAGE(PG8_SB(1, 1), b31, v21); PG8_STAGE(PG8_SA(1, 0), a3, voffA);
             PG8_WAIT_V(8); PG8_WAIT_L(0); PG8_BAR; PG8_MMA(1, 0, At, B0); PG8_MMA(1, 1, At, B1); PG8_BAR; PG8_SCHED;
-            } else {
-            PG8_LDB(B0, 0, 0); PG8_SCHED; PG8_LDA(At, 0, 0); PG8_STAGE(PG8_SA(1, 1), a1 + hstepA, voffA);
-            PG8_WAIT_L(8); PG8_BAR; PG8_WAIT_L(0); PG8_MMA(0, 0, At, B0); PG8_BAR; PG8_SCHED;
-            PG8_LDB(B1, 0, 1); PG8_STAGE(PG8_SB(0, 0), b2, voffB);
-            PG8_BAR; PG8_WAIT_L(0); PG8_MMA(0, 1, At, B1); PG8_BAR;
-            PG8_LDA(At, 0, 1); PG8_STAGE(PG8_SA(0, 0), a2, voffA);
-            PG8_BAR; PG8_WAIT_L(0); PG8_MMA(1, 0, At, B0); PG8_BAR; PG8_SCHED;
-            PG8_STAGE(PG8_SB(0, 1), b2 + hstepB, voffB);
-            PG8_WAIT_V(6); PG8_BAR; PG8_MMA(1, 1, At, B1); PG8_BAR;
-            PG8_LDB(B0, 1, 0); PG8_SCHED; PG8_LDA(At, 1, 0); PG8_STAGE(PG8_SA(0, 1), a2 + hstepA, voffA);
-            PG8_WAIT_L(8); PG8_BAR; PG8_WAIT_L(0); PG8_MMA(0, 0, At, B0); PG8_BAR; PG8_SCHED;
-            PG8_LDB(B1, 1, 1); PG8_STAGE(PG8_SB(1, 0), b3, voffB);
-            PG8_BAR; PG8_WAIT_L(0); PG8_MMA(0, 1, At, B1); PG8_BAR;
-            PG8_LDA(At, 1, 1); PG8_STAGE(PG8_SA(1, 0), a3, voffA);
-            PG8_BAR; PG8_WAIT_L(0); PG8_MMA(1, 0, At, B0); PG8_BAR; PG8_SCHED;
-            PG8_STAGE(PG8_SB(1, 1), b3 + hstepB, voffB);
-            PG8_WAIT_V(6); PG8_BAR; PG8_MMA(1, 1, At, B1); PG8_BAR;
-            }
         }
-        if constexpr (ALIGN_EPI) { if (wr == 0) PG8_BAR; }
-        E(acc, cur, wr, wc, fr, fq);
+        if (wr == 0) PG8_BAR;
+        { int l2 = lane; asm volatile("" : "+v"(l2)); E(acc, cur, wr, wc, l2 & 15, l2 >> 4); }
         if (!has_next) break;
 #pragma unroll
         for (int a = 0; a < 2; ++a)
@@ -184,11 +164,10 @@
                 for (int m = 0; m < 4; ++m)
 #pragma unroll
                     for (int n = 0; n < 2; ++n) acc[a][b][m][n] = (f32x4){0.f, 0.f, 0.f, 0.f};
-        cur = nxt; cA = nA; cB = nB; ++ui;
-        if constexpr (ALIGN_EPI) { if (wr == 1) PG8_BAR; }
+        cur = nxt; cA = nA; cB0 = nB0; cB1 = nB1; vc1[0] = vn1[0]; vc1[1] = vn1[1]; ++ui;
+        if (wr == 1) PG8_BAR;
     }
     PG8_WAIT_V(0);
-    if constexpr (!ALIGN_EPI) { if (wr == 0) PG8_BAR; }
     PG8_BAR;
 #undef PG8_SA
 #undef PG8_SB
@@ -200,43 +179,65 @@
 #undef PG8_WAIT_L
 #undef PG8_BAR
 #undef PG8_SCHED
+#undef PG8_VB1
 }
 }
 using pg8::cvt_pk_bf16;
+__device__ __forceinline__ void stg16(void* ub, unsigned vo, u32x4 v) { *(GAS u32x4*)((GAS unsigned char*)ub + vo) = v; }
+__device__ __forceinline__ u32x4 ldg16u(const void* ub, unsigned vo) { return *(const GAS u32x4*)((const GAS unsigned char*)ub + vo); }
+__device__ __forceinline__ void stg16f(void* ub, unsigned vo, f32x4 v) { *(GAS f32x4*)((GAS unsigned char*)ub + vo) = v; }
+__device__ __forceinline__ f32x4 ldg16f(const void* ub, unsigned vo) { return *(const GAS f32x4*)((const GAS unsigned char*)ub + vo); }
 typedef const f32x4 (&AccRef)[2][2][4][2];
 
 struct EpiSilu {
     static constexpr bool PERM = true;
     bf16_t* O; int ldc;
     __device__ __forceinline__ void operator()(AccRef acc, const pg8::Unit& u, int wr, int wc, int fr, int fq) const {
-        const int row0 = u.pm * 256 + wr * 64 + fr, col0 = u.pn * 256 + wc * 32 + 8 * fq;
+        bf16_t* ub = O + (size_t)u.pm * 256 * ldc + u.pn * 256; const unsigned vo = (unsigned)((wr * 64 + fr) * ldc + wc * 32 + 8 * fq) * 2u;
 #pragma unroll
         for (int ai = 0; ai < 2; ++ai)
 #pragma unroll
-            for (int m = 0; m < 4; ++m) { bf16_t* rowp = O + (size_t)(row0 + ai * 128 + m * 16) * ldc + col0;
+            for (int m = 0; m < 4; ++m)
 #pragma unroll
                 for (int bj = 0; bj < 2; ++bj) { const f32x4 v0 = acc[ai][bj][m][0], v1 = acc[ai][bj][m][1]; u32x4 w;
                     w.x = cvt_pk_bf16(silu_f(v0[0]), silu_f(v0[1])); w.y = cvt_pk_bf16(silu_f(v0[2]), silu_f(v0[3]));
                     w.z = cvt_pk_bf16(silu_f(v1[0]), silu_f(v1[1])); w.w = cvt_pk_bf16(silu_f(v1[2]), silu_f(v1[3]));
-                    *(u32x4*)(rowp + bj * 128) = w; } }
-    }
-};
-struct EpiUT {
+                    stg16(ub + (size_t)(ai * 128 + m * 16) * ldc, vo + (unsigned)(bj * 256), w); }
+    }
+};
+struct UOrder : pg8::TileOrder {
+    __device__ __forceinline__ const char* b_ptr(const pg8::Gemm& g, const pg8::Unit& u, int half) const {
+        if (u.pn < 64) { const int b = u.pn >> 3, tp = u.pn & 7; return (const char*)(g.Bt + (size_t)(b * 2048 + (half ? 1024 - 128 * tp : 128 * tp)) * 1024); }
+        return (const char*)(g.Bt + (size_t)(NLAT + (u.pn - 64) * 256 + 128 * half) * 1024);
+    }
+    __device__ __forceinline__ bool b_mirror(const pg8::Unit& u) const { return u.pn < 64; }
+    __device__ __forceinline__ bool b_fix(const pg8::Unit& u) const { return (u.pn & 7) == 0; }
+};
+struct EpiUTF {
     static constexpr bool PERM = true;
-    bf16_t* UTl; bf16_t* UTc;
+    bf16_t* UTF; bf16_t* UTc; float* AH;
     __device__ __forceinline__ void operator()(AccRef acc, const pg8::Unit& u, int wr, int wc, int fr, int fq) const {
-        const int feat0 = u.pm * 256 + wr * 64 + fr; bf16_t* base; int L;
-        if (u.pn < 64) { const int b = u.pn >> 3, l0 = (u.pn & 7) * 256; base = UTl + (size_t)b * 2048 * 2048 + l0; L = 2048; }
-        else { const int b = u.pn - 64; base = UTc + (size_t)b * 2048 * 256; L = 256; }
-        const int col0 = wc * 32 + 8 * fq;
+        const int feat0 = u.pm * 256 + wr * 64 + fr, col0 = wc * 32 + 8 * fq;
+        if (u.pn >= 64) { bf16_t* ub = UTc + (size_t)(u.pn - 64) * 2048 * 256 + (size_t)u.pm * 256 * 256; const unsigned vo = (unsigned)((wr * 64 + fr) * 256 + col0) * 2u;
+#pragma unroll
+            for (int ai = 0; ai < 2; ++ai)
+#pragma unroll
+                for (int m = 0; m < 4; ++m)
+#pragma unroll
+                    for (int bj = 0; bj < 2; ++bj) { const f32x4 v0 = acc[ai][bj][m][0], v1 = acc[ai][bj][m][1]; u32x4 w;
+                        w.x = cvt_pk_bf16(v0[0], v0[1]); w.y = cvt_pk_bf16(v0[2], v0[3]); w.z = cvt_pk_bf16(v1[0], v1[1]); w.w = cvt_pk_bf16(v1[2], v1[3]);
+                        stg16(ub + (size_t)(ai * 128 + m * 16) * 256, vo + (unsigned)(bj * 256), w); }
+            return; }
+        const int b = u.pn >> 3, tp = u.pn & 7; const bool first = (tp == 0) && (col0 == 0);
+        bf16_t* ub = UTF + ((size_t)b * 2048 + u.pm * 256) * 1024 + 128 * tp; const unsigned vo = (unsigned)((wr * 64 + fr) * 1024 + col0) * 2u;
 #pragma unroll
         for (int ai = 0; ai < 2; ++ai)
 #pragma unroll
-            for (int m = 0; m < 4; ++m) { bf16_t* rowp = base + (size_t)(feat0 + ai * 128 + m * 16) * L + col0;
-#pragma unroll
-                for (int bj = 0; bj < 2; ++bj) { const f32x4 v0 = acc[ai][bj][m][0], v1 = acc[ai][bj][m][1]; u32x4 w;
-                    w.x = cvt_pk_bf16(v0[0], v0[1]); w.y = cvt_pk_bf16(v0[2], v0[3]); w.z = cvt_pk_bf16(v1[0], v1[1]); w.w = cvt_pk_bf16(v1[2], v1[3]);
-                    *(u32x4*)(rowp + bj * 128) = w; } }
+            for (int m = 0; m < 4; ++m) { const int feat = feat0 + ai * 128 + m * 16; const float sg = ((feat & 255) <= 128) ? 1.f : -1.f;
+                f32x4 v0 = acc[ai][0][m][0] + acc[ai][1][m][0] * sg; const f32x4 v1 = acc[ai][0][m][1] + acc[ai][1][m][1] * sg;
+                if (first) { v0[0] = acc[ai][0][m][0][0]; AH[(size_t)b * 2048 + feat] = acc[ai][1][m][0][0]; }
+                u32x4 w; w.x = cvt_pk_bf16(v0[0], v0[1]); w.y = cvt_pk_bf16(v0[2], v0[3]); w.z = cvt_pk_bf16(v1[0], v1[1]); w.w = cvt_pk_bf16(v1[2], v1[3]);
+                stg16(ub + (size_t)(ai * 128 + m * 16) * 1024, vo, w); }
     }
 };
 __device__ __forceinline__ void dft_row_out(bf16_t* zrow, int mi0, const float (&d)[8], const float (&mr)[8]) {
@@ -563,35 +564,9 @@
     }
 }
 
-__device__ __forceinline__ void fold_phase(Frame& F) {
-    PHASE_IDS();
-    const bf16_t* UT = (const bf16_t*)(ws + WS_UTL); bf16_t* UTF = (bf16_t*)(ws + WS_H); float* AH = (float*)(ws + WS_RINV);
-    LAS bf16_t* scr = (LAS bf16_t*)(F.lds + wave * 4096);
-    const int gw = F.vcu * 8 + wave, NGW = F.G * 8;
-    for (int row = gw; row < 8 * 2048; row += NGW) {
-        const GAS u32x4* src = (const GAS u32x4*)(UT + (size_t)row * 2048);
-        u32x4 v[4];
-#pragma unroll
-        for (int i = 0; i < 4; ++i) v[i] = src[lane + 64 * i];
-#pragma unroll
-        for (int i = 0; i < 4; ++i) *(LAS u32x4*)(scr + 8 * (lane + 64 * i)) = v[i];
-        LDS_WAIT(); asm volatile("" ::: "memory");
-        const float sg = ((row & 255) <= 128) ? 1.f : -1.f;
-        const int l0 = 16 * lane; unsigned o[8];
-#pragma unroll
-        for (int i = 0; i < 8; ++i) { float y[2];
-#pragma unroll
-            for (int q = 0; q < 2; ++q) { const int l = l0 + 2 * i + q; const float a = bf1(scr[l]); const float m = (l == 0) ? 0.f : bf1(scr[2048 - (l == 0 ? 1 : l)]); y[q] = a + sg * m; }
-            o[i] = pk2(y[0], y[1]); }
-        GAS u32x4* dst = (GAS u32x4*)(UTF + (size_t)row * 1024 + l0);
-        dst[0] = (u32x4){o[0], o[1], o[2], o[3]}; dst[1] = (u32x4){o[4], o[5], o[6], o[7]};
-        if (lane == 0) AH[row] = bf1(scr[1024]);
-        LDS_WAIT(); asm volatile("" ::: "memory");
-    }
-}
 __device__ __forceinline__ void nyq_row_phase(Frame& F) {
     PHASE_IDS();
-    const bf16_t* UTF = (const bf16_t*)(ws + WS_H); const float* AH = (const float*)(ws + WS_RINV); bf16_t* Z = (bf16_t*)(ws + WS_Z);
+    const bf16_t* UTF = (const bf16_t*)(ws + WS_UTL); const float* AH = (const float*)(ws + WS_RINV); bf16_t* Z = (bf16_t*)(ws + WS_Z);
     const int gw = F.vcu * 8 + wave, NGW = F.G * 8;
     for (int t = gw; t < 64 * 129; t += NGW) {
         const int bg = t / 129, mt = t - bg * 129, b = bg >> 3, g = bg & 7; const int row = b * 2048 + g * 256 + mt;
@@ -609,13 +584,20 @@
 __device__ __forceinline__ bf16_t* s_chunk(unsigned char* ws, int h, int rc) {
     return rc < 64 ? (bf16_t*)(ws + WS_SA) + ((size_t)(h * 64 + rc) << 14) : (bf16_t*)(ws + WS_SB) + ((size_t)(h * 80 + rc - 64) << 14);
 }
-struct DiagOrder { int G, c; __device__ bool next(int i, pg8::Unit& u) const { const int L = i * G + c; if (L >= 72) return false; u.pm = L; u.pn = L; return true; } };
+struct DiagOrder {
+    int G, c;
+    __device__ bool next(int i, pg8::Unit& u) const { const int L = i * G + c; if (L >= 288) return false; u.aux = L / 72; u.pm = L - 72 * u.aux; u.pn = u.pm; return true; }
+    __device__ __forceinline__ const char* a_ptr(const pg8::Gemm& g, const pg8::Unit& u) const { return (const char*)(g.A + (size_t)u.pm * 256 * 1024 + u.aux * 256); }
+    __device__ __forceinline__ const char* b_ptr(const pg8::Gemm& g, const pg8::Unit& u, int half) const { return (const char*)(g.Bt + (size_t)(u.pm * 256 + 128 * half) * 1024 + u.aux * 256); }
+    __device__ __forceinline__ bool b_mirror(const pg8::Unit&) const { return false; }
+    __device__ __forceinline__ bool b_fix(const pg8::Unit&) const { return false; }
+};
 struct EpiS {
     static constexpr bool PERM = true;
-    unsigned char* ws; int h;
+    unsigned char* ws;
     __device__ __forceinline__ void operator()(AccRef acc, const pg8::Unit& u, int wr, int wc, int fr, int fq) const {
 #pragma unroll
-        for (int ai = 0; ai < 2; ++ai) { bf16_t* sp = s_chunk(ws, h, 2 * u.pm + ai);
+        for (int ai = 0; ai < 2; ++ai) { bf16_t* sp = s_chunk(ws, u.aux, 2 * u.pm + ai);
 #pragma unroll
             for (int m = 0; m < 4; ++m) { const f32x4 v0 = acc[ai][ai][m][0], v1 = acc[ai][ai][m][1]; u32x4 w;
                 w.x = cvt_pk_bf16(v0[0], v0[1]); w.y = cvt_pk_bf16(v0[2], v0[3]); w.z = cvt_pk_bf16(v1[0], v1[1]); w.w = cvt_pk_bf16(v1[2], v1[3]);
@@ -814,23 +796,19 @@
     for (int layer = 0; layer < NLAYER; ++layer) {
         const int pb = 1 + 8 * layer; const bool fourier = (layer & 1) == 0;
         unsigned char* ws = launder_ptr(args.ws);
-        const float* ADAg = (const float*)(ws + WS_ADA) + layer * 9 * 3072 + 2048;
-        const float* xin_lat = layer == 0 ? args.in[0] : args.out; const float* xin_ctx = layer == 0 ? args.in[2] : (const float*)(ws + WS_XCTX);
-        const EpiResid ER{xin_lat, xin_ctx, args.out, (float*)(ws + WS_XCTX), ADAg};
+#define MAKE_ER() const EpiResid ER{layer == 0 ? args.in[0] : args.out, layer == 0 ? args.in[2] : (const float*)(ws + WS_XCTX), args.out, (float*)(ws + WS_XCTX), (const float*)(ws + WS_ADA) + layer * 9 * 3072 + 2048}
         if (KON(1) && IN(pb)) { for (int rep = 0; rep < NREP(1); ++rep) { n_phase(F, args, layer); SEAM(pb); } }
         if (fourier) {
             bf16_t* W1 = (bf16_t*)(ws + WS_W);
             if (KON(2) && IN(pb + 1)) for (int rep = 0; rep < NREP(2); ++rep) {
                 { pg8::Gemm g{(const bf16_t*)(ws + WS_H), W1 + (size_t)2048 * 1024, 1024, 1024, 1024}; pg8::TileOrder S; S.init(72, 8, G, bx);
                   EpiSilu E{(bf16_t*)(ws + WS_Z), 2048}; pg8::gemm_phase(F.lds, F.wv, g, S, E); }
-                { pg8::Gemm g{W1, (const bf16_t*)(ws + WS_H), 1024, 1024, 1024}; pg8::TileOrder S; S.init(8, 72, G, (bx + 64) % G);
-                  EpiUT E{(bf16_t*)(ws + WS_UTL), (bf16_t*)(ws + WS_UTC)}; pg8::gemm_phase(F.lds, F.wv, g, S, E); }
+                { pg8::Gemm g{W1, (const bf16_t*)(ws + WS_H), 1024, 1024, 1024}; UOrder S; S.init(8, 72, G, (bx + 64) % G);
+                  EpiUTF E{(bf16_t*)(ws + WS_UTL), (bf16_t*)(ws + WS_UTC), (float*)(ws + WS_RINV)}; pg8::gemm_phase<EpiUTF, UOrder, true>(F.lds, F.wv, g, S, E); }
                 SEAM(pb + 1);
             }
             if (KON(3) && IN(pb + 2)) {
-                fold_phase(F);
-                if (multi) xcd_barrier(bar);
-                { pg8::Gemm g{(const bf16_t*)(ws + WS_CS), (const bf16_t*)(ws + WS_H), 1024, 1024, 1024}; pg8::TileOrder S; S.init(8, 64, G, bx);
+                { pg8::Gemm g{(const bf16_t*)(ws + WS_CS), (const bf16_t*)(ws + WS_UTL), 1024, 1024, 1024}; pg8::TileOrder S; S.init(8, 64, G, bx);
                   EpiDft<true> E{(bf16_t*)(ws + WS_Z), 2048, 0, (const float*)(ws + WS_RINV)}; pg8::gemm_phase(F.lds, F.wv, g, S, E); }
                 { pg8::Gemm g{(const bf16_t*)(ws + WS_CS256), (const bf16_t*)(ws + WS_UTC), 256, 256, 256}; pg8::TileOrder S; S.init(2, 64, G, bx);
                   EpiDft<false> E{(bf16_t*)(ws + WS_Z), 256, NLAT, nullptr}; pg8::gemm_phase(F.lds, F.wv, g, S, E); }
@@ -838,7 +816,7 @@
                 SEAM(pb + 2);
             }
             if (KON(4) && IN(pb + 3)) {
-                pg8::Gemm g{(const bf16_t*)(ws + WS_Z), W1 + (size_t)4096 * 1024, 2048, 2048, 2048}; pg8::TileOrder S; S.init(72, 4, G, bx);
+                pg8::Gemm g{(const bf16_t*)(ws + WS_Z), W1 + (size_t)4096 * 1024, 2048, 2048, 2048}; pg8::TileOrder S; S.init(72, 4, G, bx); MAKE_ER();
                 pg8::gemm_phase(F.lds, F.wv, g, S, ER);
                 SEAM(pb + 3);
             }
@@ -851,8 +829,8 @@
                 SEAM(pb + 1);
             }
             if (KON(6) && IN(pb + 2)) {
-                for (int h = 0; h < 4; ++h) { pg8::Gemm g{(const bf16_t*)(ws + WS_Q) + h * 256, (const bf16_t*)(ws + WS_K) + h * 256, 1024, 1024, 256}; DiagOrder S{G, (bx + 64 * h) % G};
-                    EpiS E{ws, h}; pg8::gemm_phase(F.lds, F.wv, g, S, E); }
+                { pg8::Gemm g{(const bf16_t*)(ws + WS_Q), (const bf16_t*)(ws + WS_K), 1024, 1024, 256}; DiagOrder S{G, bx};
+                  EpiS E{ws}; pg8::gemm_phase(F.lds, F.wv, g, S, E); }
                 if (multi) xcd_barrier(bar);
                 for (int rep = 0; rep < NREP(6); ++rep) { scan_phase(F, args, layer, 0); SEAM(pb + 2); }
             }
@@ -865,7 +843,7 @@
                 SEAM(pb + 5);
             }
             if (KON(9) && IN(pb + 6)) {
-                pg8::Gemm g{(const bf16_t*)(ws + WS_V), W1 + (size_t)6144 * 1024, 2048, 2048, 2048}; pg8::TileOrder S; S.init(72, 4, G, bx);
+                pg8::Gemm g{(const bf16_t*)(ws + WS_V), W1 + (size_t)6144 * 1024, 2048, 2048, 2048}; pg8::TileOrder S; S.init(72, 4, G, bx); MAKE_ER();
                 pg8::gemm_phase(F.lds, F.wv, g, S, ER);
                 SEAM(pb + 6);
             }
```

Result: faster. 2.400 ms (-2.8%).
